# Performance work log

Hardware: AMD Instinct MI355X
Metric: run time of the kernel (lower is better)

Reference implementation:

```python
"""Two layers of a hybrid autoregressive decoder trunk with four parallel causal token mixers.

Inputs: x (BATCH, SEQ, D_MODEL) float32, positions (BATCH, SEQ) int32, plus per-layer
parameters stacked on a leading DEPTH axis. Output: (BATCH, SEQ, D_MODEL).

Per layer:
  h = RMSNorm(x); proj = h @ W_in  (one combined projection, columns partitioned among mixers)
  o_A = NSA(compressed + selected top-k + sliding window)   (B,S,256)
  o_B = S5 complex-diagonal SSM + GLU                        (B,S,256)
  o_C = gated DeltaNet (short conv, per-head decay, chunked)  (B,S,256)
  o_D = stick-breaking attention                             (B,S,256)
  x = x + W_out( sum_m sigmoid(g_m(h)) * (o_m @ P_m) )
  x = x + SwiGLU(RMSNorm(x))
"""
import math
import jax
import jax.numpy as jnp
from jax import lax
import numpy as np

D_MODEL = 1024
BATCH = 8
SEQ = 4096
DEPTH = 2

HEAD_DIM = 64
ROT_DIM = HEAD_DIM // 4
ROPE_THETA = 500000.0
NORM_EPS = 1e-6
Q_BLOCK = 128
NEG_INF = -1e30
FORCED = 1e9

NSA_HEADS = 4
NSA_CMP_LEN = 32
NSA_CMP_STRIDE = 16
NSA_CMP_HIDDEN = 256
NSA_SLC_LEN = 64
NSA_TOPK = 16
NSA_WINDOW = 512
NSA_W = NSA_HEADS * HEAD_DIM

S5_GROUPS = 16
S5_GROUP_CH = 16
S5_W = S5_GROUPS * S5_GROUP_CH
S5_STATE = 64

GDN_HEADS = 4
GDN_CONV = 4
GDN_CHUNK = 64
GDN_W = GDN_HEADS * HEAD_DIM

SB_HEADS = 4
SB_W = SB_HEADS * HEAD_DIM

N_BRANCH = 4
BRANCH_W = NSA_W
D_FF = 256 * math.ceil(8 * D_MODEL / (3 * 256))

IN_SPLITS = (NSA_W, 6 * HEAD_DIM, 3 * NSA_HEADS, S5_W, 3 * GDN_W, GDN_HEADS, GDN_HEADS, GDN_W, 3 * SB_W, N_BRANCH * D_MODEL)
D_IN = sum(IN_SPLITS)
IN_OFFSETS = tuple(int(v) for v in np.cumsum(IN_SPLITS)[:-1])


def rms_norm(x, w):
    xf = x.astype(jnp.float32)
    y = xf * lax.rsqrt(jnp.mean(xf * xf, axis=-1, keepdims=True) + NORM_EPS)
    return (y * w.astype(jnp.float32)).astype(x.dtype)


def l2norm(x):
    return x * lax.rsqrt(jnp.sum(x * x, axis=-1, keepdims=True) + NORM_EPS)


def rope_tables(positions):
    half = ROT_DIM // 2
    inv_freq = ROPE_THETA ** (-jnp.arange(half, dtype=jnp.float32) / half)
    ang = positions.astype(jnp.float32)[..., None] * inv_freq
    return jnp.cos(ang), jnp.sin(ang)


def apply_rope(x, cos, sin):
    half = ROT_DIM // 2
    x1, x2, rest = x[..., :half], x[..., half:ROT_DIM], x[..., ROT_DIM:]
    return jnp.concatenate([x1 * cos - x2 * sin, x2 * cos + x1 * sin, rest], axis=-1).astype(x.dtype)


def masked_softmax(s, mask):
    s = jnp.where(mask, s, NEG_INF)
    m = jnp.max(s, axis=-1, keepdims=True)
    p = jnp.where(mask, jnp.exp(s - m), 0.0)
    return p / jnp.maximum(jnp.sum(p, axis=-1, keepdims=True), 1e-30)


def causal_depthwise_conv(x, w):
    k = w.shape[0]
    return lax.conv_general_dilated(x, w[:, None, :], window_strides=(1,), padding=[(k - 1, 0)],
                                    dimension_numbers=('NWC', 'WIO', 'NWC'), feature_group_count=x.shape[-1])


def nsa_mixer(q, kv, gate_logits, cos, sin, q_norm, k_norm, cmp_pos, ck_w1, ck_w2, cv_w1, cv_w2):
    B_, S_ = q.shape[:2]
    f32 = jnp.float32
    scale = HEAD_DIM ** -0.5
    q = rms_norm(q.reshape(B_, S_, NSA_HEADS, HEAD_DIM), q_norm)
    q_rot = apply_rope(q, cos[:, :, None], sin[:, :, None])
    k_c, v_c, k_s, v_s, k_w, v_w = jnp.split(kv, 6, axis=-1)
    n_cmp = (S_ - NSA_CMP_LEN) // NSA_CMP_STRIDE + 1
    cmp_start = jnp.arange(n_cmp) * NSA_CMP_STRIDE
    cmp_idx = cmp_start[:, None] + jnp.arange(NSA_CMP_LEN)[None, :]

    def compress(t, pos, w1, w2):
        blocks = (t[:, cmp_idx] + pos).reshape(B_, n_cmp, NSA_CMP_LEN * HEAD_DIM)
        return jax.nn.gelu(blocks @ w1) @ w2

    kc = rms_norm(compress(k_c, cmp_pos[0], ck_w1, ck_w2), k_norm[0])
    vc = compress(v_c, cmp_pos[1], cv_w1, cv_w2).astype(f32)
    cmp_end = cmp_start + NSA_CMP_LEN - 1
    n_slc = S_ // NSA_SLC_LEN
    top_n = min(NSA_TOPK, n_slc)
    slc_start = jnp.arange(n_slc) * NSA_SLC_LEN
    overlap = ((cmp_start[:, None] < slc_start[None, :] + NSA_SLC_LEN)
               & (cmp_start[:, None] + NSA_CMP_LEN > slc_start[None, :])).astype(f32)
    ks_blk = apply_rope(rms_norm(k_s, k_norm[1]), cos, sin).reshape(B_, n_slc, NSA_SLC_LEN, HEAD_DIM)
    vs_blk = v_s.reshape(B_, n_slc, NSA_SLC_LEN, HEAD_DIM)
    pad = ((0, 0), (NSA_WINDOW, 0), (0, 0))
    kw = jnp.pad(apply_rope(rms_norm(k_w, k_norm[2]), cos, sin), pad)
    vw = jnp.pad(v_w, pad)
    gates = jax.nn.sigmoid(gate_logits.astype(f32)).reshape(B_, S_, NSA_HEADS, 3)
    b_idx = jnp.arange(B_)[:, None, None]
    within = jnp.arange(NSA_SLC_LEN)

    def block(c):
        t0 = c * Q_BLOCK
        t = t0 + jnp.arange(Q_BLOCK)
        qb = lax.dynamic_slice_in_dim(q, t0, Q_BLOCK, axis=1)
        qrb = lax.dynamic_slice_in_dim(q_rot, t0, Q_BLOCK, axis=1)
        gb = lax.dynamic_slice_in_dim(gates, t0, Q_BLOCK, axis=1)
        s_c = jnp.einsum('bqhd,bnd->bhqn', qb, kc, preferred_element_type=f32) * scale
        p_c = masked_softmax(s_c, cmp_end[None, :] <= t[:, None])
        o_c = jnp.einsum('bhqn,bnd->bqhd', p_c, vc)
        imp = jnp.einsum('bhqn,nj->bqj', p_c, overlap)
        forced = (slc_start[None, :] == ((t // NSA_SLC_LEN) * NSA_SLC_LEN)[:, None]) | (slc_start[None, :] == 0)
        imp = jnp.where(forced, FORCED, jnp.where(slc_start[None, :] <= t[:, None], imp, NEG_INF))
        _, sel = lax.top_k(imp, top_n)
        kg = ks_blk[b_idx, sel].reshape(B_, Q_BLOCK, top_n * NSA_SLC_LEN, HEAD_DIM)
        vg = vs_blk[b_idx, sel].reshape(B_, Q_BLOCK, top_n * NSA_SLC_LEN, HEAD_DIM).astype(f32)
        kpos = (sel[..., None] * NSA_SLC_LEN + within).reshape(B_, Q_BLOCK, top_n * NSA_SLC_LEN)
        s_s = jnp.einsum('bqhd,bqkd->bhqk', qrb, kg, preferred_element_type=f32) * scale
        p_s = masked_softmax(s_s, (kpos <= t[None, :, None])[:, None])
        o_s = jnp.einsum('bhqk,bqkd->bqhd', p_s, vg)
        kwb = lax.dynamic_slice_in_dim(kw, t0, Q_BLOCK + NSA_WINDOW, axis=1)
        vwb = lax.dynamic_slice_in_dim(vw, t0, Q_BLOCK + NSA_WINDOW, axis=1).astype(f32)
        wpos = t0 - NSA_WINDOW + jnp.arange(Q_BLOCK + NSA_WINDOW)
        diff = t[:, None] - wpos[None, :]
        wmask = (diff >= 0) & (diff < NSA_WINDOW) & (wpos[None, :] >= 0)
        s_w = jnp.einsum('bqhd,bkd->bhqk', qrb, kwb, preferred_element_type=f32) * scale
        p_w = masked_softmax(s_w, wmask)
        o_w = jnp.einsum('bhqk,bkd->bqhd', p_w, vwb)
        return gb[..., 0:1] * o_c + gb[..., 1:2] * o_s + gb[..., 2:3] * o_w

    out = lax.map(block, jnp.arange(S_ // Q_BLOCK))
    return jnp.moveaxis(out, 0, 1).reshape(B_, S_, NSA_W).astype(q.dtype)


def s5_mixer(u, lam_re, lam_im, log_dt, b_re, b_im, c_re, c_im, d_skip, glu_w):
    B_, S_ = u.shape[:2]
    f32 = jnp.float32
    uf = u.astype(f32).reshape(B_, S_, S5_GROUPS, S5_GROUP_CH)
    dt = jnp.exp(log_dt.astype(f32))[:, None]
    lr, li = lam_re.astype(f32), lam_im.astype(f32)
    mag = jnp.exp(lr * dt)
    ab_re, ab_im = mag * jnp.cos(li * dt), mag * jnp.sin(li * dt)
    den = lr * lr + li * li
    f_re = ((ab_re - 1.0) * lr + ab_im * li) / den
    f_im = (ab_im * lr - (ab_re - 1.0) * li) / den
    br, bi = b_re.astype(f32), b_im.astype(f32)
    bb_re = f_re[..., None] * br - f_im[..., None] * bi
    bb_im = f_re[..., None] * bi + f_im[..., None] * br
    bu_re = jnp.einsum('bsgc,gpc->bsgp', uf, bb_re)
    bu_im = jnp.einsum('bsgc,gpc->bsgp', uf, bb_im)
    a_re = jnp.broadcast_to(ab_re, bu_re.shape)
    a_im = jnp.broadcast_to(ab_im, bu_im.shape)

    def combine(e1, e2):
        a1r, a1i, b1r, b1i = e1
        a2r, a2i, b2r, b2i = e2
        return (a2r * a1r - a2i * a1i, a2r * a1i + a2i * a1r,
                a2r * b1r - a2i * b1i + b2r, a2r * b1i + a2i * b1r + b2i)

    _, _, x_re, x_im = lax.associative_scan(combine, (a_re, a_im, bu_re, bu_im), axis=1)
    y = (jnp.einsum('gcp,bsgp->bsgc', c_re.astype(f32), x_re)
         - jnp.einsum('gcp,bsgp->bsgc', c_im.astype(f32), x_im)
         + d_skip.astype(f32).reshape(S5_GROUPS, S5_GROUP_CH) * uf)
    y = jax.nn.gelu(y.reshape(B_, S_, S5_W))
    z = y @ glu_w.astype(f32)
    return (z[..., :S5_W] * jax.nn.sigmoid(z[..., S5_W:])).astype(u.dtype)


def chunk_gated_delta_rule(q, k, v, g, beta):
    B_, S_, H, d = q.shape
    C = GDN_CHUNK
    N = S_ // C

    def to_chunks(t):
        return jnp.moveaxis(t.reshape((B_, N, C, H) + t.shape[3:]), 3, 2)

    q, k, v, g, beta = [to_chunks(t) for t in (q, k, v, g, beta)]
    G = jnp.cumsum(g, axis=-1)
    tril = jnp.tril(jnp.ones((C, C), dtype=bool))
    strict = jnp.tril(jnp.ones((C, C), dtype=bool), -1)
    decay = jnp.where(tril, jnp.exp(jnp.where(tril, G[..., :, None] - G[..., None, :], 0.0)), 0.0)
    kb = k * beta[..., None]
    vb = v * beta[..., None]
    L = jnp.where(strict, jnp.einsum('bnhid,bnhjd->bnhij', kb, k) * decay, 0.0)
    eye = jnp.eye(C, dtype=L.dtype)
    T = lax.linalg.triangular_solve(eye + L, jnp.broadcast_to(eye, L.shape), left_side=True,
                                    lower=True, unit_diagonal=True)
    u = jnp.einsum('bnhij,bnhjd->bnhid', T, vb)
    w = jnp.einsum('bnhij,bnhjd->bnhid', T, kb * jnp.exp(G)[..., None])
    a_intra = jnp.where(tril, jnp.einsum('bnhid,bnhjd->bnhij', q, k) * decay, 0.0)
    q_dec = q * jnp.exp(G)[..., None]
    k_dec = k * jnp.exp(G[..., -1:] - G)[..., None]
    g_last = jnp.exp(G[..., -1])

    def step(state, xs):
        u_i, w_i, a_i, qd_i, kd_i, gl_i = xs
        v_new = u_i - jnp.einsum('bhcd,bhde->bhce', w_i, state)
        o = jnp.einsum('bhcd,bhde->bhce', qd_i, state) + jnp.einsum('bhij,bhje->bhie', a_i, v_new)
        state = state * gl_i[..., None, None] + jnp.einsum('bhcd,bhce->bhde', kd_i, v_new)
        return state, o

    xs = tuple(jnp.moveaxis(t, 1, 0) for t in (u, w, a_intra, q_dec, k_dec, g_last))
    state0 = jnp.zeros((B_, H, d, v.shape[-1]), dtype=q.dtype)
    _, o = lax.scan(step, state0, xs)
    return o.transpose(1, 0, 3, 2, 4).reshape(B_, S_, H, v.shape[-1])


def gdn_mixer(qkv, a_in, b_in, z, conv_w, a_log, dt_bias, o_norm):
    B_, S_ = qkv.shape[:2]
    f32 = jnp.float32
    act = jax.nn.silu(causal_depthwise_conv(qkv, conv_w))
    q, k, v = [t.reshape(B_, S_, GDN_HEADS, HEAD_DIM).astype(f32) for t in jnp.split(act, 3, axis=-1)]
    q = l2norm(q) * HEAD_DIM ** -0.5
    k = l2norm(k)
    beta = jax.nn.sigmoid(b_in.astype(f32))
    g = -jnp.exp(a_log.astype(f32)) * jax.nn.softplus(a_in.astype(f32) + dt_bias.astype(f32))
    o = chunk_gated_delta_rule(q, k, v, g, beta)
    o = rms_norm(o, o_norm) * jax.nn.silu(z.astype(f32).reshape(B_, S_, GDN_HEADS, HEAD_DIM))
    return o.reshape(B_, S_, GDN_W).astype(qkv.dtype)


def stickbreaking_mixer(qkv):
    B_, S_ = qkv.shape[:2]
    f32 = jnp.float32
    q, k, v = [t.reshape(B_, S_, SB_HEADS, HEAD_DIM) for t in jnp.split(qkv, 3, axis=-1)]
    scale = HEAD_DIM ** -0.5
    outs = []
    for c in range(S_ // Q_BLOCK):
        t0 = c * Q_BLOCK
        n_k = t0 + Q_BLOCK
        z = jnp.einsum('bqhd,bkhd->bhqk', q[:, t0:n_k], k[:, :n_k], preferred_element_type=f32) * scale
        t = t0 + jnp.arange(Q_BLOCK)
        mask = jnp.arange(n_k)[None, :] < t[:, None]
        log_nb = jnp.where(mask, -jax.nn.softplus(z), 0.0)
        after = lax.cumsum(log_nb, axis=3, reverse=True) - log_nb
        weights = jnp.where(mask, jnp.exp(jax.nn.log_sigmoid(z) + after), 0.0)
        outs.append(jnp.einsum('bhqk,bkhd->bqhd', weights, v[:, :n_k].astype(f32)))
    return jnp.concatenate(outs, axis=1).reshape(B_, S_, SB_W).astype(qkv.dtype)


def swiglu_ffn(x, w_gate, w_up, w_down):
    return (jax.nn.silu(x @ w_gate) * (x @ w_up)) @ w_down


def setup_inputs(seed: int = 0) -> dict:
    key = jax.random.key(seed)
    keys = iter(jax.random.split(key, 40))
    f32 = jnp.float32
    L = DEPTH

    def nrm(shape, scale):
        return jax.random.normal(next(keys), shape, f32) * scale

    def gain(shape):
        return 1.0 + nrm(shape, 0.05)

    def unif(shape, lo, hi):
        return jax.random.uniform(next(keys), shape, f32, minval=lo, maxval=hi)

    x = nrm((BATCH, SEQ, D_MODEL), 1.0)
    positions = (jnp.arange(SEQ, dtype=jnp.int32)[None, :]
                 + jax.random.randint(next(keys), (BATCH, 1), 0, 1024, dtype=jnp.int32))
    dt_g = jnp.exp(unif((L, GDN_HEADS), math.log(1e-3), math.log(1e-1)))
    return {
        'x': x,
        'positions': positions,
        'attn_norm': gain((L, D_MODEL)),
        'w_in': nrm((L, D_MODEL, D_IN), D_MODEL ** -0.5),
        'nsa_q_norm': gain((L, HEAD_DIM)),
        'nsa_k_norm': gain((L, 3, HEAD_DIM)),
        'nsa_cmp_pos': nrm((L, 2, NSA_CMP_LEN, HEAD_DIM), 0.1),
        'nsa_cmp_k_w1': nrm((L, NSA_CMP_LEN * HEAD_DIM, NSA_CMP_HIDDEN), (NSA_CMP_LEN * HEAD_DIM) ** -0.5),
        'nsa_cmp_k_w2': nrm((L, NSA_CMP_HIDDEN, HEAD_DIM), NSA_CMP_HIDDEN ** -0.5),
        'nsa_cmp_v_w1': nrm((L, NSA_CMP_LEN * HEAD_DIM, NSA_CMP_HIDDEN), (NSA_CMP_LEN * HEAD_DIM) ** -0.5),
        'nsa_cmp_v_w2': nrm((L, NSA_CMP_HIDDEN, HEAD_DIM), NSA_CMP_HIDDEN ** -0.5),
        's5_lam_re': -0.5 + nrm((L, S5_GROUPS, S5_STATE), 0.01),
        's5_lam_im': math.pi * jnp.arange(S5_STATE, dtype=f32) + nrm((L, S5_GROUPS, S5_STATE), 0.01),
        's5_log_dt': unif((L, S5_GROUPS), math.log(1e-3), math.log(1e-1)),
        's5_b_re': nrm((L, S5_GROUPS, S5_STATE, S5_GROUP_CH), (2 * S5_GROUP_CH) ** -0.5),
        's5_b_im': nrm((L, S5_GROUPS, S5_STATE, S5_GROUP_CH), (2 * S5_GROUP_CH) ** -0.5),
        's5_c_re': nrm((L, S5_GROUPS, S5_GROUP_CH, S5_STATE), (2 * S5_STATE) ** -0.5),
        's5_c_im': nrm((L, S5_GROUPS, S5_GROUP_CH, S5_STATE), (2 * S5_STATE) ** -0.5),
        's5_d': nrm((L, S5_W), 1.0),
        's5_glu_w': nrm((L, S5_W, 2 * S5_W), S5_W ** -0.5),
        'gdn_conv_w': nrm((L, GDN_CONV, 3 * GDN_W), GDN_CONV ** -0.5),
        'gdn_a_log': jnp.log(unif((L, GDN_HEADS), 1.0, 16.0)),
        'gdn_dt_bias': dt_g + jnp.log(-jnp.expm1(-dt_g)),
        'gdn_o_norm': gain((L, HEAD_DIM)),
        'w_branch': nrm((L, N_BRANCH, BRANCH_W, D_MODEL), BRANCH_W ** -0.5),
        'w_out': nrm((L, D_MODEL, D_MODEL), D_MODEL ** -0.5),
        'ffn_norm': gain((L, D_MODEL)),
        'w_gate': nrm((L, D_MODEL, D_FF), D_MODEL ** -0.5),
        'w_up': nrm((L, D_MODEL, D_FF), D_MODEL ** -0.5),
        'w_down': nrm((L, D_FF, D_MODEL), D_FF ** -0.5),
    }


def reference(x, positions, attn_norm, w_in, nsa_q_norm, nsa_k_norm, nsa_cmp_pos, nsa_cmp_k_w1, nsa_cmp_k_w2,
              nsa_cmp_v_w1, nsa_cmp_v_w2, s5_lam_re, s5_lam_im, s5_log_dt, s5_b_re, s5_b_im, s5_c_re, s5_c_im,
              s5_d, s5_glu_w, gdn_conv_w, gdn_a_log, gdn_dt_bias, gdn_o_norm, w_branch, w_out, ffn_norm,
              w_gate, w_up, w_down):
    B_, S_, _ = x.shape
    cos, sin = rope_tables(positions)
    for l in range(DEPTH):
        h = rms_norm(x, attn_norm[l])
        proj = h @ w_in[l]
        (nsa_q, nsa_kv, nsa_g, s5_u, gdn_qkv, gdn_a, gdn_b, gdn_z, sb_qkv,
         merge_logits) = jnp.split(proj, IN_OFFSETS, axis=-1)
        o_nsa = nsa_mixer(nsa_q, nsa_kv, nsa_g, cos, sin, nsa_q_norm[l], nsa_k_norm[l], nsa_cmp_pos[l],
                          nsa_cmp_k_w1[l], nsa_cmp_k_w2[l], nsa_cmp_v_w1[l], nsa_cmp_v_w2[l])
        o_s5 = s5_mixer(s5_u, s5_lam_re[l], s5_lam_im[l], s5_log_dt[l], s5_b_re[l], s5_b_im[l],
                        s5_c_re[l], s5_c_im[l], s5_d[l], s5_glu_w[l])
        o_gdn = gdn_mixer(gdn_qkv, gdn_a, gdn_b, gdn_z, gdn_conv_w[l], gdn_a_log[l], gdn_dt_bias[l], gdn_o_norm[l])
        o_sb = stickbreaking_mixer(sb_qkv)
        gates = jax.nn.sigmoid(merge_logits.astype(jnp.float32)).reshape(B_, S_, N_BRANCH, D_MODEL).astype(x.dtype)
        merged = jnp.zeros_like(x)
        for m, o_m in enumerate((o_nsa, o_s5, o_gdn, o_sb)):
            merged = merged + gates[:, :, m] * (o_m @ w_branch[l, m])
        x = x + merged @ w_out[l]
        x = x + swiglu_ffn(rms_norm(x, ffn_norm[l]), w_gate[l], w_up[l], w_down[l])
    return x
```

## Files before the change

### kernel.hip

```cpp
#include <hip/hip_runtime.h>
#include <hip/hip_cooperative_groups.h>
#include <cstdio>
namespace cg = cooperative_groups;

typedef unsigned short u16;
typedef unsigned long long u64;
typedef __attribute__((ext_vector_type(8))) short bf16x8;
typedef __attribute__((ext_vector_type(4))) short s16x4;
typedef __attribute__((ext_vector_type(4))) float f32x4;
#define DI __device__ __forceinline__

constexpr int NB = 8, SEQ = 4096, T_ = NB * SEQ, DM = 1024, DIN = 6804, PW = 2816, DFF = 2816;
constexpr int P_Q = 0, P_KV = 256, P_S5U = 640, P_GQKV = 896, P_GZ = 1664, P_SB = 1920, P_NG = 2688, P_GA = 2700, P_GB = 2704;
constexpr float EPS = 1e-6f;
constexpr size_t MiB = 1024ull * 1024ull;
constexpr size_t WS_H = 0, WS_PROJ = 64 * MiB, WS_OM = 240 * MiB, WS_MERGED = 304 * MiB,
                 WS_GQ = 304 * MiB, WS_GK = 320 * MiB, WS_GU = 336 * MiB, WS_GW = 352 * MiB, WS_GA = 368 * MiB,
                 WS_QR = 384 * MiB, WS_OC = 400 * MiB, WS_OW = 416 * MiB, WS_Y5 = 432 * MiB,
                 WS_GG = 448 * MiB, WS_SEL = 449 * MiB, WS_COS = 450 * MiB, WS_SIN = 451 * MiB,
                 WS_ENDS = 452 * MiB, WS_CARRY = 456 * MiB, WS_KC = 460 * MiB, WS_VC = 461 * MiB, WS_HID = 462 * MiB,
                 WS_CNT = 464 * MiB, WS_W = 465 * MiB, WS_CBIAS = 449 * MiB + 512 * 1024;
constexpr size_t WT_IN = 0, WT_G = WT_IN + 2816ull * 1024 * 2, WT_BR = WT_G + 4096ull * 1024 * 2, WT_OUT = WT_BR + 4096ull * 256 * 2,
                 WT_GU = WT_OUT + 1024ull * 1024 * 2, WT_D = WT_GU + 5632ull * 1024 * 2, WT_GLU = WT_D + 1024ull * 2816 * 2,
                 WT_C1 = WT_GLU + 512ull * 256 * 2, WT_C2 = WT_C1 + 512ull * 2048 * 2, WT_END = WT_C2 + 128ull * 256 * 2;
constexpr int NPHASE = 22;
#define XCD_STATIC_LOOP(NPER, BODY) { \
    unsigned c0_ = cnt[900], c1_ = cnt[901], c2_ = cnt[902], c3_ = cnt[903], c4_ = cnt[904], c5_ = cnt[905], c6_ = cnt[906], c7_ = cnt[907]; \
    const bool ok_ = c0_ && c1_ && c2_ && c3_ && c4_ && c5_ && c6_ && c7_; \
    const unsigned mine_ = xcd == 0 ? c0_ : xcd == 1 ? c1_ : xcd == 2 ? c2_ : xcd == 3 ? c3_ : xcd == 4 ? c4_ : xcd == 5 ? c5_ : xcd == 6 ? c6_ : c7_; \
    const int start_ = ok_ ? xcd * (NPER) + xrank : (int)blockIdx.x, end_ = ok_ ? (xcd + 1) * (NPER) : 8 * (NPER), step_ = ok_ ? (int)mine_ : (int)gridDim.x; \
    for (int it = start_; it < end_; it += step_) { BODY; } }
#ifndef PROBE_DUP
#define PROBE_DUP 0
#endif
#ifndef LB2
#define LB2 2
#endif
#ifndef PHASE_MASK
#define PHASE_MASK 0x7ff
#endif

struct Params {
  const float* in[30];
  float* out;
  unsigned char* ws;
  int ph_lo, ph_hi;
};


DI int TID() { int t = threadIdx.x; asm volatile("" : "+v"(t)); return t; }
DI unsigned char* WSP(const Params& P) { size_t z = 0; asm volatile("" : "+s"(z)); return P.ws + z; }
DI const float* PIN(const Params& P, int i) { asm volatile("" : "+s"(i)); return P.in[i]; }
DI u16 f2bf(float x) { unsigned u = __float_as_uint(x); u += 0x7fffu + ((u >> 16) & 1u); return (u16)(u >> 16); }
DI float bf2f(u16 h) { return __uint_as_float(((unsigned)h) << 16); }
DI unsigned pk2(float a, float b) { return (unsigned)f2bf(a) | ((unsigned)f2bf(b) << 16); }
DI float wave_sum(float v) {
#pragma unroll
  for (int o = 1; o < 64; o <<= 1) v += __shfl_xor(v, o);
  return v;
}
DI float sigmoidf_(float x) { return 1.f / (1.f + __expf(-x)); }
DI float siluf_(float x) { return x * sigmoidf_(x); }
DI float softplusf_(float x) { return fmaxf(x, 0.f) + log1pf(__expf(-fabsf(x))); }
DI float gelu_tanh(float x) {
  float u = 0.7978845608028654f * (x + 0.044715f * x * x * x);
  float t = 1.f - 2.f / (__expf(2.f * u) + 1.f);
  return 0.5f * x * (1.f + t);
}
DI void sincos_d(double x, double& s, double& c) {
  const double TWO_PI = 6.283185307179586476925287, INV = 0.15915494309189533576888;
  double n = rint(x * INV);
  double r = x - n * TWO_PI;
  double r2 = r * r, term = 1.0, cs = 1.0, ss = 1.0;
#pragma unroll
  for (int k = 1; k <= 14; ++k) { term *= r2 * (-1.0 / (double)((2 * k - 1) * (2 * k))); cs += term; }
  term = 1.0;
#pragma unroll
  for (int k = 1; k <= 14; ++k) { term *= r2 * (-1.0 / (double)((2 * k) * (2 * k + 1))); ss += term; }
  s = r * ss; c = cs;
}
DI int next_item(unsigned* cnt, int* s_item) {
  __syncthreads();
  if (TID() == 0) *s_item = (int)atomicAdd(cnt, 1u);
  __syncthreads();
  return *s_item;
}
DI int next_tile_xcd(unsigned* cnt8, int n_per_xcd, int xcd, int* s_item) {
  asm volatile("" : "+s"(xcd));
  __syncthreads();
  if (threadIdx.x == 0) {
    int res = -1;
    for (int a = 0; a < 8; ++a) {
      int qq = (xcd + a) & 7;
      unsigned v = atomicAdd(cnt8 + qq, 1u);
      if (v < (unsigned)n_per_xcd) { res = qq * n_per_xcd + (int)v; break; }
    }
    *s_item = res;
  }
  __syncthreads();
  return *s_item;
}
DI void tile_from_q(int it, int numN, int& mt, int& nt) {
  const int per = 32 * numN, q = it / per, i = it % per, g = i / (8 * numN), rem = i % (8 * numN);
  nt = rem >> 3; mt = 32 * q + 8 * g + (rem & 7);
}
DI int proj_src_col(int pc) {
  if (pc < 640) return pc;
  if (pc < 1664) return pc + 12;
  if (pc < 2688) return pc + 20;
  if (pc < 2700) return pc - 2688 + 640;
  if (pc < 2708) return pc - 2700 + 1676;
  return pc;
}

DI uint4 addpos8(uint4 v, const float* pp) {
  uint4 o;
  o.x = pk2(bf2f((u16)(v.x & 0xffff)) + pp[0], bf2f((u16)(v.x >> 16)) + pp[1]);
  o.y = pk2(bf2f((u16)(v.y & 0xffff)) + pp[2], bf2f((u16)(v.y >> 16)) + pp[3]);
  o.z = pk2(bf2f((u16)(v.z & 0xffff)) + pp[4], bf2f((u16)(v.z >> 16)) + pp[5]);
  o.w = pk2(bf2f((u16)(v.w & 0xffff)) + pp[6], bf2f((u16)(v.w >> 16)) + pp[7]);
  return o;
}
template <int NTW>
DI void gemm2(f32x4 (&acc)[4][NTW], const u16* __restrict__ arow, long a_kstep, const float* __restrict__ apos,
              const u16* __restrict__ brow, int K, u16* sA, u16* sB) {
  constexpr int BN = 32 * NTW, BV = BN / 32, LS = 80;
  const int tid = TID(), lane = tid & 63, w = tid >> 6, r16 = lane & 15, quad = lane >> 4;
  const int wm = w >> 1, wn = w & 1;
  u16* sa_st = sA + (tid >> 1) * LS + (tid & 1) * 32;
  u16* sb_st = (BN == 128) ? (sB + (tid >> 1) * LS + (tid & 1) * 32) : (sB + (tid >> 2) * LS + (tid & 3) * 16);
  uint4 pa0, pa1, pa2, pa3, pb0, pb1, pb2, pb3;
  uint4 qa0, qa1, qa2, qa3, qb0, qb1, qb2, qb3;
  pb2 = make_uint4(0, 0, 0, 0); pb3 = pb2; qb2 = pb2; qb3 = pb2;
#define G2_LOAD(KT, a0, a1, a2, a3, b0, b1, b2, b3) { const uint4* pa_ = (const uint4*)(arow + (long)(KT) * a_kstep); \
    a0 = pa_[0]; a1 = pa_[1]; a2 = pa_[2]; a3 = pa_[3]; \
    if (apos) { const float* pp_ = apos + (KT) * 64 + (tid & 1) * 32; \
      a0 = addpos8(a0, pp_); a1 = addpos8(a1, pp_ + 8); a2 = addpos8(a2, pp_ + 16); a3 = addpos8(a3, pp_ + 24); } \
    const uint4* pb_ = (const uint4*)(brow + (long)(KT) * 64); \
    b0 = pb_[0]; b1 = pb_[1]; if (BV == 4) { b2 = pb_[2]; b3 = pb_[3]; } }
#define G2_STORE(a0, a1, a2, a3, b0, b1, b2, b3) { \
    ((uint4*)sa_st)[0] = a0; ((uint4*)sa_st)[1] = a1; ((uint4*)sa_st)[2] = a2; ((uint4*)sa_st)[3] = a3; \
    ((uint4*)sb_st)[0] = b0; ((uint4*)sb_st)[1] = b1; if (BV == 4) { ((uint4*)sb_st)[2] = b2; ((uint4*)sb_st)[3] = b3; } }
#define G2_COMPUTE() { _Pragma("unroll") for (int ks = 0; ks < 2; ++ks) { \
      bf16x8 af[4], bg[NTW]; \
      _Pragma("unroll") for (int mi = 0; mi < 4; ++mi) af[mi] = *(const bf16x8*)(sA + (wm * 64 + 16 * mi + r16) * LS + ks * 32 + quad * 8); \
      _Pragma("unroll") for (int ni = 0; ni < NTW; ++ni) bg[ni] = *(const bf16x8*)(sB + (wn * (BN / 2) + 16 * ni + r16) * LS + ks * 32 + quad * 8); \
      _Pragma("unroll") for (int mi = 0; mi < 4; ++mi) \
        _Pragma("unroll") for (int ni = 0; ni < NTW; ++ni) acc[mi][ni] = __builtin_amdgcn_mfma_f32_16x16x32_bf16(af[mi], bg[ni], acc[mi][ni], 0, 0, 0); } }
#pragma unroll
  for (int mi = 0; mi < 4; ++mi)
#pragma unroll
    for (int ni = 0; ni < NTW; ++ni) acc[mi][ni] = (f32x4){0.f, 0.f, 0.f, 0.f};
  const int nk = K >> 6;
  G2_LOAD(0, pa0, pa1, pa2, pa3, pb0, pb1, pb2, pb3)
  G2_LOAD(1, qa0, qa1, qa2, qa3, qb0, qb1, qb2, qb3)
#pragma unroll 1
  for (int kt = 0; kt < nk; kt += 2) {
    __syncthreads();
    G2_STORE(pa0, pa1, pa2, pa3, pb0, pb1, pb2, pb3)
    __syncthreads();
    if (kt + 2 < nk) G2_LOAD(kt + 2, pa0, pa1, pa2, pa3, pb0, pb1, pb2, pb3)
    G2_COMPUTE()
    __syncthreads();
    G2_STORE(qa0, qa1, qa2, qa3, qb0, qb1, qb2, qb3)
    __syncthreads();
    if (kt + 3 < nk) G2_LOAD(kt + 3, qa0, qa1, qa2, qa3, qb0, qb1, qb2, qb3)
    G2_COMPUTE()
  }
#undef G2_LOAD
#undef G2_STORE
#undef G2_COMPUTE
}
DI void g3_rowpiece(int tid, int q, bool n64, int& row, int& pc) {
  const int w = tid >> 6, lane = tid & 63, chunk = n64 ? (2 * w + q) : (4 * w + q);
  row = 8 * chunk + (lane >> 3);
  pc = (lane & 7) ^ ((row >> 1) & 7);
}
DI const u16* g3_ptr(const u16* base, long ld, int tid, int q, bool n64) {
  int row, pc; g3_rowpiece(tid, q, n64, row, pc);
  return base + (long)row * ld + pc * 8;
}
template <int NTW, bool LEAN = false>
DI void gemm3(f32x4 (&acc)[4][NTW], const u16* ap0, const u16* ap1, const u16* ap2, const u16* ap3, long a_kstep,
              const u16* bp0, const u16* bp1, const u16* bp2, const u16* bp3, int K, u16* sbase, long a16 = 0, long b16 = 0) {
  constexpr int BN = 32 * NTW, STAGE = 16384;
  const int tid = TID(), lane = tid & 63, w = tid >> 6, r16 = lane & 15, quad = lane >> 4;
  const int wm = w >> 1, wn = w & 1;
  const int sz = (r16 >> 1) & 7;
  const int wu = __builtin_amdgcn_readfirstlane(w);
#define G3_GLDS(GP, LOFF) asm volatile("s_mov_b32 m0, %1\n\ts_nop 0\n\tglobal_load_lds_dwordx4 %0, off" :: "v"(GP), "s"(LOFF) : "memory", "m0")
  const unsigned lds0 = (unsigned)(size_t)sbase;
#define G3_ISSUE(KT) { const unsigned st_ = lds0 + (((KT) & 1) ? STAGE * 2 : 0); const long ka_ = (long)(KT) * a_kstep, kb_ = (long)(KT) * 64; \
    if (BN == 128) { \
      const unsigned la_ = __builtin_amdgcn_readfirstlane(st_ + wu * 4096u); \
      G3_GLDS(ap0 + ka_, la_); G3_GLDS(ap1 + ka_, la_ + 1024u); \
      if (a16) { G3_GLDS(ap0 + (ka_ + a16), la_ + 2048u); G3_GLDS(ap1 + (ka_ + a16), la_ + 3072u); } else { G3_GLDS(ap2 + ka_, la_ + 2048u); G3_GLDS(ap3 + ka_, la_ + 3072u); } \
      G3_GLDS(bp0 + kb_, la_ + 16384u); G3_GLDS(bp1 + kb_, la_ + 17408u); \
      if (b16) { G3_GLDS(bp0 + (kb_ + b16), la_ + 18432u); G3_GLDS(bp1 + (kb_ + b16), la_ + 19456u); } else { G3_GLDS(bp2 + kb_, la_ + 18432u); G3_GLDS(bp3 + kb_, la_ + 19456u); } \
    } else { \
      const unsigned la_ = __builtin_amdgcn_readfirstlane(st_ + wu * 4096u); \
      const unsigned lb_ = __builtin_amdgcn_readfirstlane(st_ + 16384u + wu * 2048u); \
      G3_GLDS(ap0 + ka_, la_); G3_GLDS(ap1 + ka_, la_ + 1024u); G3_GLDS(ap2 + ka_, la_ + 2048u); G3_GLDS(ap3 + ka_, la_ + 3072u); \
      G3_GLDS(bp0 + kb_, lb_); G3_GLDS(bp1 + kb_, lb_ + 1024u); \
    } }
#pragma unroll
  for (int mi = 0; mi < 4; ++mi)
#pragma unroll
    for (int ni = 0; ni < NTW; ++ni) acc[mi][ni] = (f32x4){0.f, 0.f, 0.f, 0.f};
  const int nk = K >> 6;
  __syncthreads();
  G3_ISSUE(0)
#pragma unroll 1
  for (int kt = 0; kt < nk; ++kt) {
    asm volatile("s_waitcnt vmcnt(0) lgkmcnt(0)" ::: "memory");
    __builtin_amdgcn_s_barrier();
    asm volatile("" ::: "memory");
    if (kt + 1 < nk) G3_ISSUE(kt + 1)
    const u16* sAs = sbase + (kt & 1) * STAGE;
    const u16* sBs = sAs + 8192;
#pragma unroll 1
    for (int ks = 0; ks < (LEAN ? 2 : 0); ++ks) {
      const int pcol = ((ks * 4 + quad) ^ sz) * 8;
      bf16x8 af[4];
#pragma unroll
      for (int mi = 0; mi < 4; ++mi) af[mi] = *(const bf16x8*)(sAs + (wm * 64 + 16 * mi + r16) * 64 + pcol);
#pragma unroll
      for (int ni = 0; ni < NTW; ++ni) {
        bf16x8 b1 = *(const bf16x8*)(sBs + (wn * (BN / 2) + 16 * ni + r16) * 64 + pcol);
#pragma unroll
        for (int mi = 0; mi < 4; ++mi) acc[mi][ni] = __builtin_amdgcn_mfma_f32_16x16x32_bf16(af[mi], b1, acc[mi][ni], 0, 0, 0);
      }
    }
#pragma unroll
    for (int ks = 0; ks < (LEAN ? 0 : 2); ++ks) {
      const int pcol = ((ks * 4 + quad) ^ sz) * 8;
      bf16x8 af[4], bg[NTW];
#pragma unroll
      for (int mi = 0; mi < 4; ++mi) af[mi] = *(const bf16x8*)(sAs + (wm * 64 + 16 * mi + r16) * 64 + pcol);
#pragma unroll
      for (int ni = 0; ni < NTW; ++ni) bg[ni] = *(const bf16x8*)(sBs + (wn * (BN / 2) + 16 * ni + r16) * 64 + pcol);
#pragma unroll
      for (int mi = 0; mi < 4; ++mi)
#pragma unroll
        for (int ni = 0; ni < NTW; ++ni) acc[mi][ni] = __builtin_amdgcn_mfma_f32_16x16x32_bf16(af[mi], bg[ni], acc[mi][ni], 0, 0, 0);
    }
  }
#undef G3_ISSUE
#undef G3_GLDS
}
DI int g5_sw(int row) { const int q = (row >> 2) & 3; return (q == 0) ? 0 : (q == 1) ? 2 : (q == 2) ? 3 : 1; }
DI void gemm5(f32x4 (&acc)[8][4], const u16* Abase, long lda, const u16* Bbase, long ldb, int K, u16* sbase) {
  const int tid = TID(), lane = tid & 63, w = tid >> 6, r16 = lane & 15, quad = lane >> 4;
  const int wm = w >> 1, wn = w & 1;
  const int lrow = lane >> 2, pcs = ((lane & 3) ^ g5_sw(lrow)) * 8;
  const u16* ap = Abase + (long)(64 * w + lrow) * lda + pcs;
  const u16* bp = Bbase + (long)(32 * w + lrow) * ldb + pcs;
  const long a16 = 16 * lda, b16 = 16 * ldb;
  const int pcol = (quad ^ g5_sw(r16)) * 8;
  const unsigned lds0 = (unsigned)(size_t)sbase;
  const unsigned la0 = __builtin_amdgcn_readfirstlane(lds0 + (unsigned)w * 4096u);
  const unsigned lb0 = __builtin_amdgcn_readfirstlane(lds0 + 16384u + (unsigned)w * 2048u);
#define G5_GLDS(GP, LOFF) asm volatile("s_mov_b32 m0, %1\n\ts_nop 0\n\tglobal_load_lds_dwordx4 %0, off" :: "v"(GP), "s"(LOFF) : "memory", "m0")
#define G5_ISSUE(KT) { const unsigned so_ = ((KT) & 1) ? 24576u : 0u; const long ko_ = (long)(KT) * 32; \
    G5_GLDS(ap + ko_, la0 + so_); G5_GLDS(ap + (ko_ + a16), la0 + so_ + 1024u); G5_GLDS(ap + (ko_ + 2 * a16), la0 + so_ + 2048u); G5_GLDS(ap + (ko_ + 3 * a16), la0 + so_ + 3072u); \
    G5_GLDS(bp + ko_, lb0 + so_); G5_GLDS(bp + (ko_ + b16), lb0 + so_ + 1024u); }
#pragma unroll
  for (int mi = 0; mi < 8; ++mi)
#pragma unroll
    for (int ni = 0; ni < 4; ++ni) acc[mi][ni] = (f32x4){0.f, 0.f, 0.f, 0.f};
  const int nk = K >> 5;
  __syncthreads();
  G5_ISSUE(0)
#pragma unroll 1
  for (int kt = 0; kt < nk; ++kt) {
    asm volatile("s_waitcnt vmcnt(0) lgkmcnt(0)" ::: "memory");
    __builtin_amdgcn_s_barrier();
    asm volatile("" ::: "memory");
    if (kt + 1 < nk) G5_ISSUE(kt + 1)
    const u16* sAs = sbase + (kt & 1) * 12288;
    const u16* sBs = sAs + 8192;
    bf16x8 bg[4];
#pragma unroll
    for (int ni = 0; ni < 4; ++ni) bg[ni] = *(const bf16x8*)(sBs + (wn * 64 + 16 * ni + r16) * 32 + pcol);
#pragma unroll
    for (int mi = 0; mi < 8; ++mi) {
      const bf16x8 af = *(const bf16x8*)(sAs + (wm * 128 + 16 * mi + r16) * 32 + pcol);
#pragma unroll
      for (int ni = 0; ni < 4; ++ni) acc[mi][ni] = __builtin_amdgcn_mfma_f32_16x16x32_bf16(af, bg[ni], acc[mi][ni], 0, 0, 0);
    }
  }
#undef G5_GLDS
#undef G5_ISSUE
}
DI void tile_from_q256(int it, int numN, int& mt, int& nt) {
  const int per = 16 * numN, q = it / per, i = it % per, g = i / (4 * numN), rem = i % (4 * numN);
  nt = rem >> 2; mt = 16 * q + 4 * g + (rem & 3);
}
template <int NCOLS>
DI void store_tile_bf16(const u16* sC, u16* gdst, long ld, int rows_valid) {
  constexpr int CPR = NCOLS / 8, LS = NCOLS + 8;
  const int tid = TID();
#pragma unroll
  for (int q = 0; q < (128 * CPR) / 256; ++q) {
    const int c = tid + 256 * q, row = c / CPR, ch = c % CPR;
    if (row < rows_valid) *(uint4*)(gdst + (long)row * ld + ch * 8) = *(const uint4*)(sC + row * LS + ch * 8);
  }
}
DI int pair_col(int np, int& which) {
  const int nt = np >> 7, c = np & 127, wn = c >> 6, ni = (c >> 4) & 3, r = c & 15;
  which = ni >> 1;
  return nt * 64 + wn * 32 + (ni & 1) * 16 + r;
}
DI const float* conv_colptr(const Params& P, int l, int mat, int np, long& ld) {
  int which;
  switch (mat) {
    case 0: ld = DIN; return PIN(P, 3) + (long)l * DM * DIN + proj_src_col(np);
    case 1: ld = DIN; return PIN(P, 3) + (long)l * DM * DIN + 2708 + np;
    case 2: ld = DM; return PIN(P, 24) + ((long)(l * 4 + (np >> 10)) * 256) * DM + (np & 1023);
    case 3: ld = DM; return PIN(P, 25) + (long)l * DM * DM + np;
    case 4: { int o = pair_col(np, which); ld = DFF; return (which ? PIN(P, 28) : PIN(P, 27)) + (long)l * DM * DFF + o; }
    case 5: ld = DM; return PIN(P, 29) + (long)l * DFF * DM + np;
    case 6: { int o = pair_col(np, which); ld = 512; return PIN(P, 19) + (long)l * 256 * 512 + which * 256 + o; }
    case 7: ld = 256; return PIN(P, (np >> 8) ? 9 : 7) + (long)l * 2048 * 256 + (np & 255);
    default: ld = 64; return PIN(P, (np >> 6) ? 10 : 8) + (long)l * 256 * 64 + (np & 63);
  }
}
DI void phase_convert(const Params& P, int l, float* lds) {
  const int tid = TID();
  if (blockIdx.x < 64) {
    const int kv = blockIdx.x >> 5, ks = blockIdx.x & 31;
    const float* pos = PIN(P, 6) + (long)(l * 2 + kv) * 2048 + ks * 64;
    const float* w1 = PIN(P, kv ? 9 : 7) + (long)l * 2048 * 256 + (long)ks * 64 * 256 + tid;
    float a = 0.f;
#pragma unroll 8
    for (int k = 0; k < 64; ++k) a += pos[k] * w1[(long)k * 256];
    ((float*)(WSP(P) + WS_CBIAS))[(kv * 32 + ks) * 256 + tid] = a;
  }
  const int NB_[9] = {44, 64, 64, 16, 88, 16, 8, 8, 2};
  const int KB_[9] = {16, 16, 4, 16, 16, 44, 4, 32, 4};
  const size_t OFF_[9] = {WT_IN, WT_G, WT_BR, WT_OUT, WT_GU, WT_D, WT_GLU, WT_C1, WT_C2};
  for (int it = blockIdx.x; it < 4648; it += gridDim.x) {
    int r = it, mat = 0, nbk = 0, kbk = 0; size_t off = 0;
#pragma unroll
    for (int q = 0; q < 9; ++q) { int n = NB_[q] * KB_[q]; if (r >= 0 && r < n) { mat = q; nbk = NB_[q]; kbk = KB_[q]; off = OFF_[q]; r -= 100000; } else if (r >= 0) r -= n; }
    r += 100000;
    const int nb = r / kbk, kb = r % kbk, K = kbk * 64;
    (void)nbk;
    __syncthreads();
    {
      const int n = tid & 63;
      long ld; const float* cp = conv_colptr(P, l, mat, nb * 64 + n, ld);
#pragma unroll 4
      for (int q = 0; q < 16; ++q) { int k = (tid >> 6) + 4 * q; lds[n * 65 + k] = cp[(long)(kb * 64 + k) * ld]; }
    }
    __syncthreads();
    u16* dst = (u16*)(WSP(P) + WS_W + off);
#pragma unroll
    for (int q = 0; q < 2; ++q) {
      int c = tid + 256 * q, n = c >> 3, k8 = (c & 7) * 8;
      const float* sp = lds + n * 65 + k8;
      uint4 v; v.x = pk2(sp[0], sp[1]); v.y = pk2(sp[2], sp[3]); v.z = pk2(sp[4], sp[5]); v.w = pk2(sp[6], sp[7]);
      *(uint4*)(dst + (long)(nb * 64 + n) * K + kb * 64 + k8) = v;
    }
  }
}

DI void st_mma(f32x4 (&st)[4], const u16* sK, const bf16x8 (&bq)[2], int lane) {
  const int r = lane & 15, quad = lane >> 4;
#pragma unroll
  for (int mt = 0; mt < 4; ++mt) {
    f32x4 a = {0.f, 0.f, 0.f, 0.f};
#pragma unroll
    for (int ks = 0; ks < 2; ++ks) {
      bf16x8 kf = *(const bf16x8*)(sK + (16 * mt + r) * 72 + ks * 32 + quad * 8);
      a = __builtin_amdgcn_mfma_f32_16x16x32_bf16(kf, bq[ks], a, 0, 0, 0);
    }
    st[mt] = a;
  }
}
DI void pv_mma(f32x4 (&ot)[4], const u16* sVt, const f32x4 (&p)[4], int lane) {
  const int r = lane & 15, quad = lane >> 4;
#pragma unroll
  for (int ks = 0; ks < 2; ++ks) {
    uint4 pu;
    pu.x = pk2(p[2 * ks][0], p[2 * ks][1]); pu.y = pk2(p[2 * ks][2], p[2 * ks][3]);
    pu.z = pk2(p[2 * ks + 1][0], p[2 * ks + 1][1]); pu.w = pk2(p[2 * ks + 1][2], p[2 * ks + 1][3]);
    bf16x8 pb = __builtin_bit_cast(bf16x8, pu);
#pragma unroll
    for (int dt = 0; dt < 4; ++dt) {
      const u16* vrow = sVt + (16 * dt + r) * 72;
      s16x4 lo = *(const s16x4*)(vrow + ((32 * ks + 4 * quad) ^ (16 * dt)));
      s16x4 hi = *(const s16x4*)(vrow + ((32 * ks + 16 + 4 * quad) ^ (16 * dt)));
      bf16x8 vf = __builtin_shufflevector(lo, hi, 0, 1, 2, 3, 4, 5, 6, 7);
      ot[dt] = __builtin_amdgcn_mfma_f32_16x16x32_bf16(vf, pb, ot[dt], 0, 0, 0);
    }
  }
}
DI void load_tile(u16* dst, const u16* src, long ld) {
  const int tid = TID();
#pragma unroll
  for (int i = 0; i < 2; ++i) {
    int c = tid + 256 * i, row = c >> 3, ch = c & 7;
    uint4 v = *(const uint4*)(src + (long)row * ld + ch * 8);
    *(uint4*)(dst + row * 72 + ch * 8) = v;
  }
}
DI void load_tile_T(u16* dst, const u16* src, long ld) {
  const int tid = TID();
#pragma unroll
  for (int i = 0; i < 2; ++i) {
    int c = tid + 256 * i, row = c >> 3, ch = c & 7;
    uint4 v = *(const uint4*)(src + (long)row * ld + ch * 8);
    const unsigned* vv = (const unsigned*)&v;
#pragma unroll
    for (int q = 0; q < 4; ++q) {
      dst[(ch * 8 + 2 * q) * 72 + row] = (u16)(vv[q] & 0xffff);
      dst[(ch * 8 + 2 * q + 1) * 72 + row] = (u16)(vv[q] >> 16);
    }
  }
}
DI void load_q_nsa(u16* dst, const u16* src, long ld) {
  const int tid = TID();
#pragma unroll
  for (int i = 0; i < 2; ++i) {
    int c = tid + 256 * i, row = c >> 3, ch = c & 7;
    uint4 v = *(const uint4*)(src + (long)(row & 15) * ld + (row >> 4) * 64 + ch * 8);
    *(uint4*)(dst + row * 72 + ch * 8) = v;
  }
}
DI void load_qfrag(bf16x8 (&bq)[2], const u16* sQ, int w, int lane) {
  const int r = lane & 15, quad = lane >> 4;
  bq[0] = *(const bf16x8*)(sQ + (16 * w + r) * 72 + quad * 8);
  bq[1] = *(const bf16x8*)(sQ + (16 * w + r) * 72 + 32 + quad * 8);
}
DI float quad_max(float v) { v = fmaxf(v, __shfl_xor(v, 16)); v = fmaxf(v, __shfl_xor(v, 32)); return v; }
DI float quad_sum(float v) { v += __shfl_xor(v, 16); v += __shfl_xor(v, 32); return v; }

DI void softmax_tile(f32x4 (&st)[4], const bool (&msk)[4][4], float& m, float& l, f32x4 (&ot)[4]) {
  float tm = -1e30f;
#pragma unroll
  for (int mt = 0; mt < 4; ++mt)
#pragma unroll
    for (int j = 0; j < 4; ++j) { float s = st[mt][j] * 0.125f; st[mt][j] = s; if (msk[mt][j]) tm = fmaxf(tm, s); }
  tm = quad_max(tm);
  float mn = fmaxf(m, tm);
  float alpha = __expf(m - mn);
  float ps = 0.f;
#pragma unroll
  for (int mt = 0; mt < 4; ++mt)
#pragma unroll
    for (int j = 0; j < 4; ++j) { float p = msk[mt][j] ? __expf(st[mt][j] - mn) : 0.f; st[mt][j] = p; ps += p; }
  l = l * alpha + ps;
  m = mn;
#pragma unroll
  for (int dt = 0; dt < 4; ++dt)
#pragma unroll
    for (int j = 0; j < 4; ++j) ot[dt][j] *= alpha;
}

DI void phase_rmsnorm(const float* __restrict__ x, const float* __restrict__ wgt, u16* __restrict__ H) {
  const int lane = TID() & 63, w = TID() >> 6;
  const int gw = blockIdx.x * 4 + w, nw = gridDim.x * 4;
  for (int row = gw; row < T_; row += nw) {
    const float4* xr = (const float4*)(x + (long)row * DM);
    float4 v[4]; float s = 0.f;
#pragma unroll
    for (int j = 0; j < 4; ++j) { v[j] = xr[lane + 64 * j]; s += v[j].x * v[j].x + v[j].y * v[j].y + v[j].z * v[j].z + v[j].w * v[j].w; }
    s = wave_sum(s);
    float r = rsqrtf(s * (1.f / DM) + EPS);
#pragma unroll
    for (int j = 0; j < 4; ++j) {
      float4 g = ((const float4*)wgt)[lane + 64 * j];
      uint2 o; o.x = pk2(v[j].x * r * g.x, v[j].y * r * g.y); o.y = pk2(v[j].z * r * g.z, v[j].w * r * g.w);
      *(uint2*)(H + (long)row * DM + (lane + 64 * j) * 4) = o;
    }
  }
}
DI void phase_rope_table(const int* __restrict__ positions, float* __restrict__ COS, float* __restrict__ SIN) {
  const float invf[8] = {1.0f, 0.1939227432012558f, 0.03760603070259094f, 0.007292664609849453f,
                         0.0014142135623842478f, 0.00027424818836152554f, 5.3182957344688475e-05f, 1.0313385246263351e-05f};
  for (int idx = blockIdx.x * 256 + TID(); idx < T_ * 8; idx += gridDim.x * 256) {
    int i = idx & 7;
    float f = invf[0];
#pragma unroll
    for (int q = 1; q < 8; ++q) f = (i == q) ? invf[q] : f;
    float ang = (float)positions[idx >> 3] * f;
    double s, c; sincos_d((double)ang, s, c);
    COS[idx] = (float)c; SIN[idx] = (float)s;
  }
}

struct S5Coef { float ar, ai; float bbr[16], bbi[16]; };
DI void s5_coef(const Params& P, int l, int g, int p, S5Coef& C) {
  float dt = expf(PIN(P, 13)[l * 16 + g]);
  float lr = PIN(P, 11)[(l * 16 + g) * 64 + p], li = PIN(P, 12)[(l * 16 + g) * 64 + p];
  float mag = expf(lr * dt);
  double s, c; sincos_d((double)(li * dt), s, c);
  C.ar = mag * (float)c; C.ai = mag * (float)s;
  float den = lr * lr + li * li;
  float fr = ((C.ar - 1.f) * lr + C.ai * li) / den;
  float fi = (C.ai * lr - (C.ar - 1.f) * li) / den;
  const float* br = PIN(P, 14) + ((long)(l * 16 + g) * 64 + p) * 16;
  const float* bi = PIN(P, 15) + ((long)(l * 16 + g) * 64 + p) * 16;
#pragma unroll
  for (int c2 = 0; c2 < 16; ++c2) {
    float b_r = br[c2], b_i = bi[c2];
    C.bbr[c2] = fr * b_r - fi * b_i;
    C.bbi[c2] = fr * b_i + fi * b_r;
  }
}
DI void s5_load_u(float* su, const u16* PROJ, int b, int chunk, int g, int lane) {
  const u16* src = PROJ + ((long)(b * SEQ + chunk * 64 + lane)) * PW + P_S5U + g * 16;
  uint4 v0 = ((const uint4*)src)[0], v1 = ((const uint4*)src)[1];
  const unsigned* a = (const unsigned*)&v0; const unsigned* c = (const unsigned*)&v1;
  float* d = su + lane * 16;
#pragma unroll
  for (int q = 0; q < 4; ++q) { d[2 * q] = bf2f((u16)(a[q] & 0xffff)); d[2 * q + 1] = bf2f((u16)(a[q] >> 16)); }
#pragma unroll
  for (int q = 0; q < 4; ++q) { d[8 + 2 * q] = bf2f((u16)(c[q] & 0xffff)); d[8 + 2 * q + 1] = bf2f((u16)(c[q] >> 16)); }
}

DI void s5_pass1_item(const Params& P, int l, int it, float* lds) {
  const int lane = TID() & 63, w = TID() >> 6;
  const int gq = it & 3, chunk = (it >> 2) & 63, b = it >> 8;
  const int g = gq * 4 + w;
  const u16* PROJ = (const u16*)(WSP(P) + WS_PROJ);
  float* su = lds + w * 1024;
  S5Coef C; s5_coef(P, l, g, lane, C);
  s5_load_u(su, PROJ, b, chunk, g, lane);
  __syncthreads();
  float xr = 0.f, xi = 0.f;
#pragma unroll 4
  for (int t = 0; t < 64; ++t) {
    const f32x4* up = (const f32x4*)(su + t * 16);
    float br = 0.f, bi = 0.f;
#pragma unroll
    for (int q = 0; q < 4; ++q) {
      f32x4 u = up[q];
#pragma unroll
      for (int e = 0; e < 4; ++e) { br += u[e] * C.bbr[4 * q + e]; bi += u[e] * C.bbi[4 * q + e]; }
    }
    float nr = C.ar * xr - C.ai * xi + br;
    float ni = C.ar * xi + C.ai * xr + bi;
    xr = nr; xi = ni;
  }
  float2* ENDS = (float2*)(WSP(P) + WS_ENDS);
  ENDS[((long)(b * 64 + chunk) * 16 + g) * 64 + lane] = make_float2(xr, xi);
}

DI void s5_carry_item(const Params& P, int l, int it) {
  const int idx = it * 256 + TID();
  const int b = idx >> 10, gp = idx & 1023, g = gp >> 6, p = gp & 63;
  float dt = expf(PIN(P, 13)[l * 16 + g]);
  float lr = PIN(P, 11)[(l * 16 + g) * 64 + p], li = PIN(P, 12)[(l * 16 + g) * 64 + p];
  float mag = expf(lr * dt * 64.f);
  double s, c; sincos_d((double)(li * dt) * 64.0, s, c);
  float ar = mag * (float)c, ai = mag * (float)s;
  const float2* ENDS = (const float2*)(WSP(P) + WS_ENDS);
  float2* CARRY = (float2*)(WSP(P) + WS_CARRY);
  float xr = 0.f, xi = 0.f;
  for (int ch = 0; ch < 64; ++ch) {
    long o = ((long)(b * 64 + ch) * 16 + g) * 64 + p;
    CARRY[o] = make_float2(xr, xi);
    float2 e = ENDS[o];
    float nr = ar * xr - ai * xi + e.x;
    float ni = ar * xi + ai * xr + e.y;
    xr = nr; xi = ni;
  }
}

DI void s5_pass2_item(const Params& P, int l, int it, float* lds) {
  const int lane = TID() & 63, w = TID() >> 6, r16 = lane & 15, quad = lane >> 4;
  const int gq = it & 3, chunk = (it >> 2) & 63, b = it >> 8;
  const int g = gq * 4 + w;
  const u16* PROJ = (const u16*)(WSP(P) + WS_PROJ);
  u16* Y5 = (u16*)(WSP(P) + WS_Y5);
  float* su = lds + w * 1024;
  u16* sX = (u16*)(lds + 4096) + w * (32 * 136);
  S5Coef C; s5_coef(P, l, g, lane, C);
  bf16x8 bfr[4];
#pragma unroll
  for (int ks = 0; ks < 4; ++ks) {
    const float* src = PIN(P, (ks < 2) ? 16 : 17) + ((long)(l * 16 + g) * 16 + r16) * 64 + (ks & 1) * 32 + quad * 8;
    const float4 v0 = ((const float4*)src)[0], v1 = ((const float4*)src)[1];
    const float sg = (ks < 2) ? 1.f : -1.f;
    uint4 pu; pu.x = pk2(sg * v0.x, sg * v0.y); pu.y = pk2(sg * v0.z, sg * v0.w); pu.z = pk2(sg * v1.x, sg * v1.y); pu.w = pk2(sg * v1.z, sg * v1.w);
    bfr[ks] = __builtin_bit_cast(bf16x8, pu);
  }
  const float dsk = PIN(P, 18)[l * 256 + g * 16 + r16];
  s5_load_u(su, PROJ, b, chunk, g, lane);
  __syncthreads();
  const float2 c0 = ((const float2*)(WSP(P) + WS_CARRY))[((long)(b * 64 + chunk) * 16 + g) * 64 + lane];
  float xr = c0.x, xi = c0.y;
  for (int half = 0; half < 2; ++half) {
#pragma unroll 4
    for (int tt = 0; tt < 32; ++tt) {
      const int t = half * 32 + tt;
      const f32x4* up = (const f32x4*)(su + t * 16);
      float br0 = 0.f, bi0 = 0.f, br1 = 0.f, bi1 = 0.f;
#pragma unroll
      for (int q = 0; q < 4; ++q) {
        f32x4 u = up[q];
        br0 += u[0] * C.bbr[4 * q + 0]; bi0 += u[0] * C.bbi[4 * q + 0];
        br1 += u[1] * C.bbr[4 * q + 1]; bi1 += u[1] * C.bbi[4 * q + 1];
        br0 += u[2] * C.bbr[4 * q + 2]; bi0 += u[2] * C.bbi[4 * q + 2];
        br1 += u[3] * C.bbr[4 * q + 3]; bi1 += u[3] * C.bbi[4 * q + 3];
      }
      const float nr = C.ar * xr - C.ai * xi + (br0 + br1);
      const float ni = C.ar * xi + C.ai * xr + (bi0 + bi1);
      xr = nr; xi = ni;
      sX[tt * 136 + lane] = f2bf(xr);
      sX[tt * 136 + 64 + lane] = f2bf(xi);
    }
    __syncthreads();
#pragma unroll
    for (int mt = 0; mt < 2; ++mt) {
      f32x4 acc = {0.f, 0.f, 0.f, 0.f};
#pragma unroll
      for (int ks = 0; ks < 4; ++ks) {
        const bf16x8 af = *(const bf16x8*)(sX + (16 * mt + r16) * 136 + ks * 32 + quad * 8);
        acc = __builtin_amdgcn_mfma_f32_16x16x32_bf16(af, bfr[ks], acc, 0, 0, 0);
      }
#pragma unroll
      for (int j = 0; j < 4; ++j) {
        const int t = half * 32 + 16 * mt + 4 * quad + j;
        const float y = acc[j] + dsk * su[t * 16 + r16];
        Y5[((long)(b * SEQ + chunk * 64 + t)) * 256 + g * 16 + r16] = f2bf(gelu_tanh(y));
      }
    }
    __syncthreads();
  }
}

DI void nsa_prep_item(const Params& P, int l, int it) {
  const int lane = TID() & 63, w = TID() >> 6;
  u16* PROJ = (u16*)(WSP(P) + WS_PROJ);
  u16* QR = (u16*)(WSP(P) + WS_QR);
  const float* COS = (const float*)(WSP(P) + WS_COS);
  const float* SIN = (const float*)(WSP(P) + WS_SIN);
  for (int tt = 0; tt < 4; ++tt) {
    const long t = (long)it * 16 + w * 4 + tt;
    const float cs = COS[t * 8 + (lane & 7)], sn = SIN[t * 8 + (lane & 7)];
#pragma unroll
    for (int g = 0; g < 6; ++g) {
      const int col = (g < 4) ? (P_Q + g * 64) : (g == 4 ? P_KV + 128 : P_KV + 256);
      const float wg = (g < 4) ? PIN(P, 4)[l * 64 + lane] : PIN(P, 5)[(l * 3 + (g - 3)) * 64 + lane];
      u16* ptr = PROJ + t * PW + col + lane;
      float v = bf2f(*ptr);
      float ss = wave_sum(v * v);
      float y = v * rsqrtf(ss * (1.f / 64.f) + EPS) * wg;
      float pr = __shfl_xor(y, 8);
      float rot = (lane < 8) ? (y * cs - pr * sn) : ((lane < 16) ? (y * cs + pr * sn) : y);
      if (g < 4) { *ptr = f2bf(y); QR[t * 256 + g * 64 + lane] = f2bf(rot); }
      else *ptr = f2bf(rot);
    }
  }
}

DI void cmp1_tile(const Params& P, int l, int ct, u16* sA, u16* sB) {
  const int tid = TID(), lane = tid & 63, w = tid >> 6, r16 = lane & 15, quad = lane >> 4, wm = w >> 1, wn = w & 1;
  const int kv = ct >> 5, mt = (ct >> 1) & 15, nt = ct & 1;
  const u16* PROJ = (const u16*)(WSP(P) + WS_PROJ);
  u16* HID = (u16*)(WSP(P) + WS_HID);
  const u16* apq[4];
#pragma unroll
  for (int q = 0; q < 4; ++q) {
    int row, pc; g3_rowpiece(tid, q, false, row, pc);
    int gr = mt * 128 + row; if (gr > 2039) gr = 2039;
    const int b = gr / 255, n = gr % 255;
    apq[q] = PROJ + ((long)(b * SEQ + 16 * n)) * PW + P_KV + kv * 64 + pc * 8;
  }
  const u16* Bb = (const u16*)(WSP(P) + WS_W + WT_C1) + ((long)(kv * 256 + nt * 128)) * 2048;
  f32x4 acc[4][4];
  gemm3<4>(acc, apq[0], apq[1], apq[2], apq[3], PW,
           g3_ptr(Bb, 2048, tid, 0, false), g3_ptr(Bb, 2048, tid, 1, false), g3_ptr(Bb, 2048, tid, 2, false), g3_ptr(Bb, 2048, tid, 3, false), 2048, sA);
  {
    const float* PART = (const float*)(WSP(P) + WS_CBIAS) + (long)kv * 32 * 256;
#pragma unroll
    for (int ni = 0; ni < 4; ++ni) {
      const int col = nt * 128 + wn * 64 + 16 * ni + r16;
      float bsum = 0.f;
      for (int sl = 0; sl < 32; ++sl) bsum += PART[sl * 256 + col];
#pragma unroll
      for (int mi = 0; mi < 4; ++mi)
#pragma unroll
        for (int j = 0; j < 4; ++j) acc[mi][ni][j] += bsum;
    }
  }
  __syncthreads();
#pragma unroll
  for (int mi = 0; mi < 4; ++mi)
#pragma unroll
    for (int ni = 0; ni < 4; ++ni)
#pragma unroll
      for (int j = 0; j < 4; ++j) sA[(wm * 64 + 16 * mi + 4 * quad + j) * 136 + wn * 64 + 16 * ni + r16] = f2bf(gelu_tanh(acc[mi][ni][j]));
  __syncthreads();
  store_tile_bf16<128>(sA, HID + ((long)kv * 2048 + mt * 128) * 256 + nt * 128, 256, 2040 - mt * 128);
}
DI void cmp2_tile(const Params& P, int l, int ct, u16* sA, u16* sB, float* sSS) {
  const int tid = TID(), lane = tid & 63, w = tid >> 6, r16 = lane & 15, quad = lane >> 4, wm = w >> 1, wn = w & 1;
  const int kv = ct >> 4, mt = ct & 15;
  const u16* HID = (const u16*)(WSP(P) + WS_HID);
  u16* OUT = (u16*)(WSP(P) + (kv ? WS_VC : WS_KC));
  const u16* Ab = HID + ((long)kv * 2048 + mt * 128) * 256;
  const u16* Bb = (const u16*)(WSP(P) + WS_W + WT_C2) + (long)kv * 64 * 256;
  f32x4 acc[4][2];
  gemm3<2>(acc, g3_ptr(Ab, 256, tid, 0, false), g3_ptr(Ab, 256, tid, 1, false), g3_ptr(Ab, 256, tid, 2, false), g3_ptr(Ab, 256, tid, 3, false), 64,
           g3_ptr(Bb, 256, tid, 0, true), g3_ptr(Bb, 256, tid, 1, true), nullptr, nullptr, 256, sA);
  __syncthreads();
  if (tid < 128) sSS[tid] = 0.f;
  __syncthreads();
#pragma unroll
  for (int mi = 0; mi < 4; ++mi)
#pragma unroll
    for (int j = 0; j < 4; ++j) {
      float ss = acc[mi][0][j] * acc[mi][0][j] + acc[mi][1][j] * acc[mi][1][j];
      ss += __shfl_xor(ss, 1); ss += __shfl_xor(ss, 2); ss += __shfl_xor(ss, 4); ss += __shfl_xor(ss, 8);
      if (r16 == 0) atomicAdd(&sSS[wm * 64 + 16 * mi + 4 * quad + j], ss);
    }
  __syncthreads();
#pragma unroll
  for (int mi = 0; mi < 4; ++mi)
#pragma unroll
    for (int j = 0; j < 4; ++j) {
      const int rl = wm * 64 + 16 * mi + 4 * quad + j, row = mt * 128 + rl;
      const float sc = (kv == 0) ? rsqrtf(sSS[rl] * (1.f / 64.f) + EPS) : 1.f;
      if (row < 2040) {
        int b = row / 255, n = row % 255;
#pragma unroll
        for (int ni = 0; ni < 2; ++ni) {
          int col = wn * 32 + 16 * ni + r16;
          float v = acc[mi][ni][j] * sc;
          if (kv == 0) v *= PIN(P, 5)[(l * 3 + 0) * 64 + col];
          OUT[((long)(b * 256 + n)) * 64 + col] = f2bf(v);
        }
      }
    }
}

DI void gdn_p1_item(const Params& P, int l, int it, float* lds) {
  const int tid = TID(), lane = tid & 63, w = tid >> 6, r16 = lane & 15, quad = lane >> 4;
  const int chunk = it & 63, h = (it >> 6) & 3, b = it >> 8;
  const long ci = it;
  const u16* PROJ = (const u16*)(WSP(P) + WS_PROJ);
  float* sq = lds;
  float* sk = lds + 64 * 65;
  float* sv = lds + 2 * 64 * 65;
  float* sG = lds + 3 * 64 * 65;
  float* sBeta = sG + 64;
  float* sg = sBeta + 64;
  u16* sQb = (u16*)(sg + 64);
  u16* sKb = sQb + 64 * 72;
  const float* cw = PIN(P, 20) + (long)l * 4 * 768;
  if (tid < 192) {
    const int cp = tid % 96, th = tid / 96;
    const int c0 = 2 * cp, which = c0 >> 6, d = c0 & 63, C = which * 256 + h * 64 + d;
    float w0[4], w1[4];
#pragma unroll
    for (int k = 0; k < 4; ++k) { w0[k] = cw[k * 768 + C]; w1[k] = cw[k * 768 + C + 1]; }
    unsigned v[35];
    const int s0 = chunk * 64 + th * 32 - 3;
    const u16* src = PROJ + ((long)(b * SEQ + s0)) * PW + P_GQKV + C;
#pragma unroll
    for (int k = 0; k < 35; ++k) v[k] = (s0 + k >= 0) ? *(const unsigned*)(src + (long)k * PW) : 0u;
    float* dst = lds + which * 64 * 65 + (th * 32) * 65 + d;
#pragma unroll
    for (int tt = 0; tt < 32; ++tt) {
      float a0 = 0.f, a1 = 0.f;
#pragma unroll
      for (int k = 0; k < 4; ++k) { a0 += w0[k] * bf2f((u16)(v[tt + k] & 0xffff)); a1 += w1[k] * bf2f((u16)(v[tt + k] >> 16)); }
      dst[tt * 65] = siluf_(a0); dst[tt * 65 + 1] = siluf_(a1);
    }
  }
  __syncthreads();
  if (tid < 128) {
    float* base = (tid < 64) ? sq : sk;
    u16* bb = (tid < 64) ? sQb : sKb;
    const int row = tid & 63;
    float ss = 0.f;
#pragma unroll 8
    for (int d = 0; d < 64; ++d) { float x = base[row * 65 + d]; ss += x * x; }
    const float sc = rsqrtf(ss + EPS) * ((tid < 64) ? 0.125f : 1.f);
#pragma unroll 8
    for (int d = 0; d < 64; d += 2) {
      const float x0 = base[row * 65 + d] * sc, x1 = base[row * 65 + d + 1] * sc;
      base[row * 65 + d] = x0; base[row * 65 + d + 1] = x1;
      *(unsigned*)(bb + row * 72 + d) = pk2(x0, x1);
    }
  } else if (tid < 192) {
    const int row = tid - 128;
    const long t = (long)(b * SEQ + chunk * 64 + row);
    const float bl = bf2f(PROJ[t * PW + P_GB + h]);
    const float al = bf2f(PROJ[t * PW + P_GA + h]);
    sBeta[row] = sigmoidf_(bl);
    sg[row] = -expf(PIN(P, 21)[l * 4 + h]) * softplusf_(al + PIN(P, 22)[l * 4 + h]);
  }
  __syncthreads();
  if (tid < 64) {
    float x = sg[tid];
#pragma unroll
    for (int o = 1; o < 64; o <<= 1) { float u = __shfl_up(x, o); if (tid >= o) x += u; }
    sG[tid] = x;
    ((float*)(WSP(P) + WS_GG))[ci * 64 + tid] = x;
  }
  __syncthreads();
  f32x4 lreg[4];
  {
    const f32x4 Gi4 = *(const f32x4*)(sG + 16 * w + 4 * quad);
    const f32x4 Bi4 = *(const f32x4*)(sBeta + 16 * w + 4 * quad);
    u16* GA = (u16*)(WSP(P) + WS_GA) + ci * 4096;
#pragma unroll
    for (int nt = 0; nt < 4; ++nt) {
      f32x4 aq = {0.f, 0.f, 0.f, 0.f}, ak = {0.f, 0.f, 0.f, 0.f};
#pragma unroll
      for (int ks = 0; ks < 2; ++ks) {
        const bf16x8 fq = *(const bf16x8*)(sQb + (16 * w + r16) * 72 + ks * 32 + quad * 8);
        const bf16x8 fk = *(const bf16x8*)(sKb + (16 * w + r16) * 72 + ks * 32 + quad * 8);
        const bf16x8 fb = *(const bf16x8*)(sKb + (16 * nt + r16) * 72 + ks * 32 + quad * 8);
        aq = __builtin_amdgcn_mfma_f32_16x16x32_bf16(fq, fb, aq, 0, 0, 0);
        ak = __builtin_amdgcn_mfma_f32_16x16x32_bf16(fk, fb, ak, 0, 0, 0);
      }
      const int j = 16 * nt + r16;
      const float Gj = sG[j];
#pragma unroll
      for (int jj = 0; jj < 4; ++jj) {
        const int i = 16 * w + 4 * quad + jj;
        const float dec = __expf(Gi4[jj] - Gj);
        GA[i * 64 + j] = f2bf((j <= i) ? aq[jj] * dec : 0.f);
        const float lv = (j < i) ? Bi4[jj] * ak[jj] * dec : 0.f;
        sq[i * 65 + j] = lv;
        lreg[nt][jj] = lv;
      }
    }
  }
  {
    u16* GQ = (u16*)(WSP(P) + WS_GQ) + ci * 4096;
#pragma unroll
    for (int q = 0; q < 2; ++q) { const int c = tid + 256 * q, row = c >> 3, ch = c & 7; *(uint4*)(GQ + row * 64 + ch * 8) = *(const uint4*)(sQb + row * 72 + ch * 8); }
    const int i = tid >> 2, j0 = (tid & 3) * 16;
    u16* GK = (u16*)(WSP(P) + WS_GK) + ci * 4096 + i * 64 + j0;
    unsigned ok[8];
#pragma unroll
    for (int q = 0; q < 8; ++q) ok[q] = pk2(sk[(j0 + 2 * q) * 65 + i], sk[(j0 + 2 * q + 1) * 65 + i]);
    ((uint4*)GK)[0] = make_uint4(ok[0], ok[1], ok[2], ok[3]); ((uint4*)GK)[1] = make_uint4(ok[4], ok[5], ok[6], ok[7]);
  }
  __syncthreads();
  u16* sLb = sQb;
  u16* sXT = sKb;
  {
    const int i = tid >> 2, j0 = (tid & 3) * 16;
    const float bi = sBeta[i], eg = __expf(sG[i]);
#pragma unroll
    for (int jj = 0; jj < 16; ++jj) { sv[i * 65 + j0 + jj] *= bi; sk[i * 65 + j0 + jj] *= bi * eg; }
#pragma unroll
    for (int nt = 0; nt < 4; ++nt)
#pragma unroll
      for (int jj = 0; jj < 4; ++jj) sLb[(16 * w + 4 * quad + jj) * 72 + 16 * nt + r16] = f2bf(lreg[nt][jj]);
  }
  __syncthreads();
#pragma unroll 1
  for (int bi = 0; bi < 4; ++bi) {
    if (tid < 128) {
      float* buf = (tid < 64) ? sv : sk;
      const int col = tid & 63;
      float x[16];
#pragma unroll
      for (int r = 0; r < 16; ++r) {
        float a0 = buf[(16 * bi + r) * 65 + col], a1 = 0.f;
#pragma unroll
        for (int j = 0; j + 1 < r; j += 2) { a0 -= sq[(16 * bi + r) * 65 + 16 * bi + j] * x[j]; a1 -= sq[(16 * bi + r) * 65 + 16 * bi + j + 1] * x[j + 1]; }
        if (r & 1) a0 -= sq[(16 * bi + r) * 65 + 16 * bi + r - 1] * x[r - 1];
        x[r] = a0 + a1;
        buf[(16 * bi + r) * 65 + col] = x[r];
      }
      uint4 p0, p1;
      p0.x = pk2(x[0], x[1]); p0.y = pk2(x[2], x[3]); p0.z = pk2(x[4], x[5]); p0.w = pk2(x[6], x[7]);
      p1.x = pk2(x[8], x[9]); p1.y = pk2(x[10], x[11]); p1.z = pk2(x[12], x[13]); p1.w = pk2(x[14], x[15]);
      *(uint4*)(sXT + tid * 24) = p0; *(uint4*)(sXT + tid * 24 + 8) = p1;
    }
    __syncthreads();
    if (bi < 3) {
#pragma unroll
      for (int q = 0; q < 2; ++q) {
        const int nt = 2 * w + q, colg = 16 * nt + r16;
        bf16x8 bx = *(const bf16x8*)(sXT + colg * 24 + (quad & 1) * 8);
        if (quad >= 2) bx = (bf16x8){0, 0, 0, 0, 0, 0, 0, 0};
        float* buf = (colg < 64) ? sv : sk;
        const int cc = colg & 63;
        for (int bk = bi + 1; bk < 4; ++bk) {
          const bf16x8 al = *(const bf16x8*)(sLb + (16 * bk + r16) * 72 + 16 * bi + quad * 8);
          f32x4 c = {0.f, 0.f, 0.f, 0.f};
          c = __builtin_amdgcn_mfma_f32_16x16x32_bf16(al, bx, c, 0, 0, 0);
#pragma unroll
          for (int jj = 0; jj < 4; ++jj) buf[(16 * bk + 4 * quad + jj) * 65 + cc] -= c[jj];
        }
      }
    }
    __syncthreads();
  }
  {
    const int i = tid >> 2, j0 = (tid & 3) * 16;
    u16* GU = (u16*)(WSP(P) + WS_GU) + ci * 4096 + i * 64 + j0;
    u16* GW = (u16*)(WSP(P) + WS_GW) + ci * 4096 + i * 64 + j0;
    unsigned ou[8], ow[8];
#pragma unroll
    for (int q = 0; q < 8; ++q) {
      ou[q] = pk2(sv[i * 65 + j0 + 2 * q], sv[i * 65 + j0 + 2 * q + 1]);
      ow[q] = pk2(sk[i * 65 + j0 + 2 * q], sk[i * 65 + j0 + 2 * q + 1]);
    }
    ((uint4*)GU)[0] = make_uint4(ou[0], ou[1], ou[2], ou[3]); ((uint4*)GU)[1] = make_uint4(ou[4], ou[5], ou[6], ou[7]);
    ((uint4*)GW)[0] = make_uint4(ow[0], ow[1], ow[2], ow[3]); ((uint4*)GW)[1] = make_uint4(ow[4], ow[5], ow[6], ow[7]);
  }
}

DI void unpack8(const u16* p, float (&o)[8]) {
  uint4 v = *(const uint4*)p;
  o[0] = bf2f((u16)(v.x & 0xffff)); o[1] = bf2f((u16)(v.x >> 16));
  o[2] = bf2f((u16)(v.y & 0xffff)); o[3] = bf2f((u16)(v.y >> 16));
  o[4] = bf2f((u16)(v.z & 0xffff)); o[5] = bf2f((u16)(v.z >> 16));
  o[6] = bf2f((u16)(v.w & 0xffff)); o[7] = bf2f((u16)(v.w >> 16));
}
DI void st_kt(u16* sKt, int c8, int row, uint4 k) {
  sKt[(c8 + 0) * 72 + row] = (u16)(k.x & 0xffff); sKt[(c8 + 1) * 72 + row] = (u16)(k.x >> 16);
  sKt[(c8 + 2) * 72 + row] = (u16)(k.y & 0xffff); sKt[(c8 + 3) * 72 + row] = (u16)(k.y >> 16);
  sKt[(c8 + 4) * 72 + row] = (u16)(k.z & 0xffff); sKt[(c8 + 5) * 72 + row] = (u16)(k.z >> 16);
  sKt[(c8 + 6) * 72 + row] = (u16)(k.w & 0xffff); sKt[(c8 + 7) * 72 + row] = (u16)(k.w >> 16);
}
DI uint2 pack4bf(const f32x4& v) { uint2 r; r.x = pk2(v[0], v[1]); r.y = pk2(v[2], v[3]); return r; }
DI void gdn_p2_item(const Params& P, int it, float* lds) {
  const int tid = TID(), lane = tid & 63, w = tid >> 6, r16 = lane & 15, quad = lane >> 4;
  const int es = it & 3, bh = it >> 2, b = bh >> 2, h = bh & 3;
  u16* sW = (u16*)lds;
  u16* sQ = sW + 64 * 72;
  u16* sAm = sQ + 64 * 72;
  u16* sKt = sAm + 64 * 72;
  u16* sSt = sKt + 64 * 72;
  u16* sVnT = sSt + 16 * 72;
  u16* sVdT = sVnT + 16 * 72;
  float* sG = (float*)(sVdT + 16 * 72);
  const u16* GQ = (const u16*)(WSP(P) + WS_GQ); const u16* GK = (const u16*)(WSP(P) + WS_GK);
  const u16* GU = (const u16*)(WSP(P) + WS_GU); const u16* GW = (const u16*)(WSP(P) + WS_GW);
  const u16* GA = (const u16*)(WSP(P) + WS_GA); const float* GG = (const float*)(WSP(P) + WS_GG);
  u16* ORAW = (u16*)(WSP(P) + WS_OM) + (long)2 * T_ * 256;
  f32x4 S = {0.f, 0.f, 0.f, 0.f};
  const int irow = 16 * w + 4 * quad;
  uint4 rw0, rw1, rq0, rq1, ra0, ra1, rk0, rk1; u16 ru0, ru1, ru2, ru3; float rg = 0.f;
  const int c0 = tid, c1 = tid + 256;
  const long off0 = (c0 >> 3) * 64 + (c0 & 7) * 8, off1 = (c1 >> 3) * 64 + (c1 & 7) * 8;
#define GDN_GLOAD(CH) { long ci_ = (long)bh * 64 + (CH); \
    rw0 = *(const uint4*)(GW + ci_ * 4096 + off0); rw1 = *(const uint4*)(GW + ci_ * 4096 + off1); \
    rq0 = *(const uint4*)(GQ + ci_ * 4096 + off0); rq1 = *(const uint4*)(GQ + ci_ * 4096 + off1); \
    ra0 = *(const uint4*)(GA + ci_ * 4096 + off0); ra1 = *(const uint4*)(GA + ci_ * 4096 + off1); \
    rk0 = *(const uint4*)(GK + ci_ * 4096 + off0); rk1 = *(const uint4*)(GK + ci_ * 4096 + off1); \
    const u16* up_ = GU + ci_ * 4096 + irow * 64 + es * 16 + r16; \
    ru0 = up_[0]; ru1 = up_[64]; ru2 = up_[128]; ru3 = up_[192]; \
    if (tid < 64) rg = GG[ci_ * 64 + tid]; }
  GDN_GLOAD(0)
  for (int ch = 0; ch < 64; ++ch) {
    __syncthreads();
    {
      const int row0 = c0 >> 3, c80 = (c0 & 7) * 8, row1 = c1 >> 3, c81 = (c1 & 7) * 8;
      *(uint4*)(sW + row0 * 72 + c80) = rw0; *(uint4*)(sW + row1 * 72 + c81) = rw1;
      *(uint4*)(sQ + row0 * 72 + c80) = rq0; *(uint4*)(sQ + row1 * 72 + c81) = rq1;
      *(uint4*)(sAm + row0 * 72 + c80) = ra0; *(uint4*)(sAm + row1 * 72 + c81) = ra1;
      *(uint4*)(sKt + row0 * 72 + c80) = rk0; *(uint4*)(sKt + row1 * 72 + c81) = rk1;
    }
    if (tid < 64) sG[tid] = rg;
    *(uint2*)(sSt + r16 * 72 + irow) = pack4bf(S);
    const f32x4 uc = {bf2f(ru0), bf2f(ru1), bf2f(ru2), bf2f(ru3)};
    __syncthreads();
    if (ch + 1 < 64) GDN_GLOAD(ch + 1)
    f32x4 ws = {0.f, 0.f, 0.f, 0.f}, qs = {0.f, 0.f, 0.f, 0.f};
#pragma unroll
    for (int ks = 0; ks < 2; ++ks) {
      const bf16x8 bS = *(const bf16x8*)(sSt + r16 * 72 + ks * 32 + quad * 8);
      const bf16x8 aW = *(const bf16x8*)(sW + (16 * w + r16) * 72 + ks * 32 + quad * 8);
      const bf16x8 aQ = *(const bf16x8*)(sQ + (16 * w + r16) * 72 + ks * 32 + quad * 8);
      ws = __builtin_amdgcn_mfma_f32_16x16x32_bf16(aW, bS, ws, 0, 0, 0);
      qs = __builtin_amdgcn_mfma_f32_16x16x32_bf16(aQ, bS, qs, 0, 0, 0);
    }
    const float Gl = sG[63];
    const f32x4 G4 = *(const f32x4*)(sG + irow);
    f32x4 vn, vd;
#pragma unroll
    for (int j = 0; j < 4; ++j) { vn[j] = uc[j] - ws[j]; vd[j] = vn[j] * __expf(Gl - G4[j]); }
    *(uint2*)(sVnT + r16 * 72 + irow) = pack4bf(vn);
    *(uint2*)(sVdT + r16 * 72 + irow) = pack4bf(vd);
    __syncthreads();
    f32x4 av = {0.f, 0.f, 0.f, 0.f}, kv = {0.f, 0.f, 0.f, 0.f};
#pragma unroll
    for (int ks = 0; ks < 2; ++ks) {
      const bf16x8 bVn = *(const bf16x8*)(sVnT + r16 * 72 + ks * 32 + quad * 8);
      const bf16x8 bVd = *(const bf16x8*)(sVdT + r16 * 72 + ks * 32 + quad * 8);
      const bf16x8 aA = *(const bf16x8*)(sAm + (16 * w + r16) * 72 + ks * 32 + quad * 8);
      const bf16x8 aK = *(const bf16x8*)(sKt + (16 * w + r16) * 72 + ks * 32 + quad * 8);
      av = __builtin_amdgcn_mfma_f32_16x16x32_bf16(aA, bVn, av, 0, 0, 0);
      kv = __builtin_amdgcn_mfma_f32_16x16x32_bf16(aK, bVd, kv, 0, 0, 0);
    }
    {
      u16* op = ORAW + ((long)(b * SEQ + ch * 64 + irow)) * 256 + h * 64 + es * 16 + r16;
#pragma unroll
      for (int j = 0; j < 4; ++j) op[j * 256] = f2bf(__expf(G4[j]) * qs[j] + av[j]);
    }
    const float gl = __expf(Gl);
#pragma unroll
    for (int j = 0; j < 4; ++j) S[j] = S[j] * gl + kv[j];
  }
#undef GDN_GLOAD
}
DI void gdn_post_item(const Params& P, int l, int it) {
  const int lane = TID() & 63, w = TID() >> 6;
  const u16* PROJ = (const u16*)(WSP(P) + WS_PROJ);
  u16* O = (u16*)(WSP(P) + WS_OM) + (long)2 * T_ * 256;
  const float wn = PIN(P, 23)[l * 64 + lane];
#pragma unroll 4
  for (int q = 0; q < 16; ++q) {
    long t = (long)it * 16 + w * 4 + (q >> 2); int h = q & 3;
    float o = bf2f(O[t * 256 + h * 64 + lane]);
    float ss = wave_sum(o * o);
    float y = o * rsqrtf(ss * (1.f / 64.f) + EPS) * wn;
    float z = bf2f(PROJ[t * PW + P_GZ + h * 64 + lane]);
    O[t * 256 + h * 64 + lane] = f2bf(y * siluf_(z));
  }
}

DI void kv_gload(uint4& k0, uint4& k1, uint4& v0, uint4& v1, const u16* ksrc, const u16* vsrc, long ld) {
  const int tid = TID(), r0 = tid >> 3, ch = tid & 7;
  k0 = *(const uint4*)(ksrc + (long)r0 * ld + ch * 8); k1 = *(const uint4*)(ksrc + (long)(r0 + 32) * ld + ch * 8);
  v0 = *(const uint4*)(vsrc + (long)r0 * ld + ch * 8); v1 = *(const uint4*)(vsrc + (long)(r0 + 32) * ld + ch * 8);
}
DI void k_gload(uint4& k0, uint4& k1, const u16* ksrc, long ld) {
  const int tid = TID(), r0 = tid >> 3, ch = tid & 7;
  k0 = *(const uint4*)(ksrc + (long)r0 * ld + ch * 8); k1 = *(const uint4*)(ksrc + (long)(r0 + 32) * ld + ch * 8);
}
DI void k_store(const uint4& k0, const uint4& k1, u16* sK) {
  const int tid = TID(), r0 = tid >> 3, ch = tid & 7;
  *(uint4*)(sK + r0 * 72 + ch * 8) = k0; *(uint4*)(sK + (r0 + 32) * 72 + ch * 8) = k1;
}
DI void kv_store(const uint4& k0, const uint4& k1, const uint4& v0, const uint4& v1, u16* sK, u16* sVt) {
  const int tid = TID(), r0 = tid >> 3, ch = tid & 7;
  *(uint4*)(sK + r0 * 72 + ch * 8) = k0; *(uint4*)(sK + (r0 + 32) * 72 + ch * 8) = k1;
  const int ksw = 16 * (ch >> 1);
  st_kt(sVt, ch * 8, r0 ^ ksw, v0); st_kt(sVt, ch * 8, (r0 + 32) ^ ksw, v1);
}
DI void sb_attn_item(const Params& P, int it, u16* sQ, u16* sK, u16* sVt) {
  const int tid = TID(), lane = tid & 63, w = tid >> 6, r16 = lane & 15, quad = lane >> 4;
  const int qb = 63 - (it >> 5), bh = it & 31, b = bh >> 2, h = bh & 3;
  const u16* PROJ = (const u16*)(WSP(P) + WS_PROJ);
  u16* OUT = (u16*)(WSP(P) + WS_OM) + (long)3 * T_ * 256;
  const long tb = (long)b * SEQ;
  load_tile(sQ, PROJ + (tb + qb * 64) * PW + P_SB + h * 64, PW);
  __syncthreads();
  bf16x8 bq[2]; load_qfrag(bq, sQ, w, lane);
  const int tq = qb * 64 + 16 * w + r16;
  f32x4 ot[4];
#pragma unroll
  for (int dt = 0; dt < 4; ++dt) ot[dt] = (f32x4){0.f, 0.f, 0.f, 0.f};
  float R = 0.f;
  uint4 pk0, pk1, pv0, pv1;
  kv_gload(pk0, pk1, pv0, pv1, PROJ + (tb + qb * 64) * PW + P_SB + 256 + h * 64, PROJ + (tb + qb * 64) * PW + P_SB + 512 + h * 64, PW);
  for (int kb = qb; kb >= 0; --kb) {
    if (__syncthreads_and(R < -104.f)) break;
    kv_store(pk0, pk1, pv0, pv1, sK, sVt);
    __syncthreads();
    if (kb > 0) kv_gload(pk0, pk1, pv0, pv1, PROJ + (tb + (kb - 1) * 64) * PW + P_SB + 256 + h * 64, PROJ + (tb + (kb - 1) * 64) * PW + P_SB + 512 + h * 64, PW);
    f32x4 st[4];
    st_mma(st, sK, bq, lane);
    float gs[4], zz[4][4], x[4][4];
#pragma unroll
    for (int mt = 0; mt < 4; ++mt) {
      float g = 0.f;
#pragma unroll
      for (int j = 0; j < 4; ++j) {
        int s = kb * 64 + 16 * mt + 4 * quad + j;
        float z = st[mt][j] * 0.125f;
        float sp = softplusf_(z);
        bool mk = s < tq;
        x[mt][j] = mk ? -sp : 0.f;
        zz[mt][j] = mk ? (z - sp) : -1e30f;
        g += x[mt][j];
      }
      gs[mt] = g;
    }
    float hm = 0.f, tot_all = 0.f;
    f32x4 pw[4];
#pragma unroll
    for (int mt = 3; mt >= 0; --mt) {
      float g = gs[mt];
      float v1 = __shfl_down(g, 16), v2 = __shfl_down(g, 32), v3 = __shfl_down(g, 48);
      float hq = (quad < 3 ? v1 : 0.f) + (quad < 2 ? v2 : 0.f) + (quad < 1 ? v3 : 0.f);
      float tot = quad_sum(g);
      float base = R + hm + hq;
      float e3 = 0.f, e2 = x[mt][3], e1 = e2 + x[mt][2], e0 = e1 + x[mt][1];
      pw[mt][0] = __expf(zz[mt][0] + base + e0);
      pw[mt][1] = __expf(zz[mt][1] + base + e1);
      pw[mt][2] = __expf(zz[mt][2] + base + e2);
      pw[mt][3] = __expf(zz[mt][3] + base + e3);
      hm += tot; tot_all += tot;
    }
    R += tot_all;
    pv_mma(ot, sVt, pw, lane);
  }
  const long t = tb + tq;
#pragma unroll
  for (int dt = 0; dt < 4; ++dt) {
    uint2 ov; ov.x = pk2(ot[dt][0], ot[dt][1]); ov.y = pk2(ot[dt][2], ot[dt][3]);
    *(uint2*)(OUT + t * 256 + h * 64 + 16 * dt + 4 * quad) = ov;
  }
}

DI void win_attn_item(const Params& P, int it, u16* sQ, u16* sKunused, u16* sVunused) {
  const int tid = TID(), lane = tid & 63, w = tid >> 6, r16 = lane & 15, quad = lane >> 4;
  const int tbk = 127 - (it >> 3), b = it & 7;
  u16* sK = sQ + 128 * 72;
  u16* sVt = sK + 64 * 72;
  (void)sKunused; (void)sVunused;
  const u16* PROJ = (const u16*)(WSP(P) + WS_PROJ);
  const u16* QR = (const u16*)(WSP(P) + WS_QR);
  u16* OW = (u16*)(WSP(P) + WS_OW);
  const long tb = (long)b * SEQ;
  const int t0 = tbk * 32;
#pragma unroll
  for (int i = 0; i < 4; ++i) {
    const int c = tid + 256 * i, row = c >> 3, ch = c & 7;
    *(uint4*)(sQ + row * 72 + ch * 8) = *(const uint4*)(QR + (tb + t0 + (row & 31)) * 256 + (row >> 5) * 64 + ch * 8);
  }
  __syncthreads();
  bf16x8 bq[2][2];
  int tq[2];
#pragma unroll
  for (int qt = 0; qt < 2; ++qt) {
    const int rowq = 32 * w + 16 * qt + r16;
    bq[qt][0] = *(const bf16x8*)(sQ + rowq * 72 + quad * 8);
    bq[qt][1] = *(const bf16x8*)(sQ + rowq * 72 + 32 + quad * 8);
    tq[qt] = t0 + 16 * qt + r16;
  }
  f32x4 ot[2][4];
#pragma unroll
  for (int qt = 0; qt < 2; ++qt)
#pragma unroll
    for (int dt = 0; dt < 4; ++dt) ot[qt][dt] = (f32x4){0.f, 0.f, 0.f, 0.f};
  float m[2] = {-1e30f, -1e30f}, lsum[2] = {0.f, 0.f};
  const int lo = (t0 - 511) > 0 ? (t0 - 511) : 0;
  const int kb_lo = lo >> 6, kb_hi = (t0 + 31) >> 6;
  uint4 pk0, pk1, pv0, pv1;
  kv_gload(pk0, pk1, pv0, pv1, PROJ + (tb + kb_lo * 64) * PW + P_KV + 256, PROJ + (tb + kb_lo * 64) * PW + P_KV + 320, PW);
  for (int kb = kb_lo; kb <= kb_hi; ++kb) {
    __syncthreads();
    kv_store(pk0, pk1, pv0, pv1, sK, sVt);
    __syncthreads();
    if (kb < kb_hi) kv_gload(pk0, pk1, pv0, pv1, PROJ + (tb + (kb + 1) * 64) * PW + P_KV + 256, PROJ + (tb + (kb + 1) * 64) * PW + P_KV + 320, PW);
#pragma unroll
    for (int qt = 0; qt < 2; ++qt) {
      f32x4 st[4];
      st_mma(st, sK, bq[qt], lane);
      bool msk[4][4];
#pragma unroll
      for (int mt = 0; mt < 4; ++mt)
#pragma unroll
        for (int j = 0; j < 4; ++j) { int s = kb * 64 + 16 * mt + 4 * quad + j; int df = tq[qt] - s; msk[mt][j] = (df >= 0) && (df < 512); }
      softmax_tile(st, msk, m[qt], lsum[qt], ot[qt]);
      pv_mma(ot[qt], sVt, st, lane);
    }
  }
#pragma unroll
  for (int qt = 0; qt < 2; ++qt) {
    const float ls = quad_sum(lsum[qt]);
    const float inv = 1.f / fmaxf(ls, 1e-30f);
    const long t = tb + tq[qt];
#pragma unroll
    for (int dt = 0; dt < 4; ++dt) {
      uint2 ov; ov.x = pk2(ot[qt][dt][0] * inv, ot[qt][dt][1] * inv); ov.y = pk2(ot[qt][dt][2] * inv, ot[qt][dt][3] * inv);
      *(uint2*)(OW + t * 256 + w * 64 + 16 * dt + 4 * quad) = ov;
    }
  }
}

DI void cmp_attn_item(const Params& P, int it, u16* sQ, u16* sK, u16* sVt, float* sImp) {
  const int tid = TID(), lane = tid & 63, w = tid >> 6, r16 = lane & 15, quad = lane >> 4;
  const int tbk = 255 - (it >> 3), b = it & 7;
  const u16* PROJ = (const u16*)(WSP(P) + WS_PROJ);
  const u16* KC = (const u16*)(WSP(P) + WS_KC) + (long)b * 256 * 64;
  const u16* VC = (const u16*)(WSP(P) + WS_VC) + (long)b * 256 * 64;
  u16* OC = (u16*)(WSP(P) + WS_OC);
  u64* SEL = (u64*)(WSP(P) + WS_SEL);
  const long tb = (long)b * SEQ;
  const int t0 = tbk * 16;
  load_q_nsa(sQ, PROJ + (tb + t0) * PW + P_Q, PW);
  for (int e = tid; e < 4 * 16 * 64; e += 256) sImp[e] = 0.f;
  __syncthreads();
  bf16x8 bq[2]; load_qfrag(bq, sQ, w, lane);
  const int tq = t0 + r16;
  const int nv = (tq >= 31) ? ((tq - 31) >> 4) + 1 : 0;
  const int nvmax = (t0 + 15 >= 31) ? ((t0 + 15 - 31) >> 4) + 1 : 0;
  const int ntile = (nvmax + 63) >> 6;
  float m = -1e30f, lsum = 0.f;
  uint4 pk0, pk1, pv0, pv1;
  if (ntile > 0) k_gload(pk0, pk1, KC, 64);
  for (int kt = 0; kt < ntile; ++kt) {
    __syncthreads();
    k_store(pk0, pk1, sK);
    __syncthreads();
    if (kt + 1 < ntile) k_gload(pk0, pk1, KC + (kt + 1) * 64 * 64, 64);
    f32x4 st[4];
    st_mma(st, sK, bq, lane);
    float tm = -1e30f;
#pragma unroll
    for (int mt = 0; mt < 4; ++mt)
#pragma unroll
      for (int j = 0; j < 4; ++j) { int n = kt * 64 + 16 * mt + 4 * quad + j; float s = st[mt][j] * 0.125f; st[mt][j] = s; if (n < nv) tm = fmaxf(tm, s); }
    tm = quad_max(tm);
    float mn = fmaxf(m, tm);
    float ps = 0.f;
#pragma unroll
    for (int mt = 0; mt < 4; ++mt)
#pragma unroll
      for (int j = 0; j < 4; ++j) { int n = kt * 64 + 16 * mt + 4 * quad + j; if (n < nv) ps += __expf(st[mt][j] - mn); }
    lsum = lsum * __expf(m - mn) + ps;
    m = mn;
  }
  lsum = quad_sum(lsum);
  const float inv = (lsum > 0.f) ? 1.f / lsum : 0.f;
  f32x4 ot[4];
#pragma unroll
  for (int dt = 0; dt < 4; ++dt) ot[dt] = (f32x4){0.f, 0.f, 0.f, 0.f};
  float carry = 0.f;
  if (ntile > 0) kv_gload(pk0, pk1, pv0, pv1, KC, VC, 64);
  for (int kt = 0; kt < ntile; ++kt) {
    __syncthreads();
    kv_store(pk0, pk1, pv0, pv1, sK, sVt);
    __syncthreads();
    if (kt + 1 < ntile) kv_gload(pk0, pk1, pv0, pv1, KC + (kt + 1) * 64 * 64, VC + (kt + 1) * 64 * 64, 64);
    f32x4 st[4];
    st_mma(st, sK, bq, lane);
#pragma unroll
    for (int mt = 0; mt < 4; ++mt)
#pragma unroll
      for (int j = 0; j < 4; ++j) { int n = kt * 64 + 16 * mt + 4 * quad + j; st[mt][j] = (n < nv) ? __expf(st[mt][j] * 0.125f - m) * inv : 0.f; }
    pv_mma(ot, sVt, st, lane);
    float prevlast = carry;
#pragma unroll
    for (int mt = 0; mt < 4; ++mt) {
      float pl = st[mt][3];
      float fd = __shfl_up(pl, 16);
      float pprev = (quad > 0) ? fd : prevlast;
      float v = st[mt][0] + st[mt][1] + st[mt][2] + st[mt][3] + pprev;
      sImp[(w * 16 + r16) * 64 + kt * 16 + mt * 4 + quad] = v;
      prevlast = __shfl_down(pl, 48);
    }
    carry = prevlast;
  }
  {
    const long t = tb + tq;
#pragma unroll
    for (int dt = 0; dt < 4; ++dt) {
      uint2 ov; ov.x = pk2(ot[dt][0], ot[dt][1]); ov.y = pk2(ot[dt][2], ot[dt][3]);
      *(uint2*)(OC + t * 256 + w * 64 + 16 * dt + 4 * quad) = ov;
    }
  }
  __syncthreads();
  for (int q = 0; q < 4; ++q) {
    const int tok = 4 * w + q, t = t0 + tok;
    float v = sImp[(0 * 16 + tok) * 64 + lane] + sImp[(1 * 16 + tok) * 64 + lane] + sImp[(2 * 16 + tok) * 64 + lane] + sImp[(3 * 16 + tok) * 64 + lane];
    const int cur = t >> 6;
    if (lane == 0 || lane == cur) v = 1e9f;
    else if (lane * 64 > t) v = -1e30f;
    int cnt = 0;
#pragma unroll
    for (int i2 = 0; i2 < 64; ++i2) {
      float vi = __builtin_bit_cast(float, __builtin_amdgcn_readlane(__builtin_bit_cast(int, v), i2));
      cnt += (vi > v || (vi == v && i2 < lane)) ? 1 : 0;
    }
    u64 mask = __ballot(cnt < 16);
    if (lane == 0) SEL[tb + t] = mask;
  }
}

DI void sel_attn_item(const Params& P, int it, u16* sQ, u16* sKunused, u16* sVunused) {
  const int tid = TID(), lane = tid & 63, w = tid >> 6, r16 = lane & 15, quad = lane >> 4;
  const int tbk = 127 - (it >> 3), b = it & 7;
  u16* sK = sQ + 128 * 72;
  u16* sVt = sK + 64 * 72;
  (void)sKunused; (void)sVunused;
  const u16* PROJ = (const u16*)(WSP(P) + WS_PROJ);
  const u16* QR = (const u16*)(WSP(P) + WS_QR);
  const u16* OC = (const u16*)(WSP(P) + WS_OC);
  const u16* OW = (const u16*)(WSP(P) + WS_OW);
  const u64* SEL = (const u64*)(WSP(P) + WS_SEL);
  u16* OUT = (u16*)(WSP(P) + WS_OM);
  const long tb = (long)b * SEQ;
  const int t0 = tbk * 32;
#pragma unroll
  for (int i = 0; i < 4; ++i) {
    const int c = tid + 256 * i, row = c >> 3, ch = c & 7;
    *(uint4*)(sQ + row * 72 + ch * 8) = *(const uint4*)(QR + (tb + t0 + (row & 31)) * 256 + (row >> 5) * 64 + ch * 8);
  }
  __syncthreads();
  bf16x8 bq[2][2];
  int tq[2]; u64 mysel[2];
#pragma unroll
  for (int qt = 0; qt < 2; ++qt) {
    const int rowq = 32 * w + 16 * qt + r16;
    bq[qt][0] = *(const bf16x8*)(sQ + rowq * 72 + quad * 8);
    bq[qt][1] = *(const bf16x8*)(sQ + rowq * 72 + 32 + quad * 8);
    tq[qt] = t0 + 16 * qt + r16;
    mysel[qt] = SEL[tb + tq[qt]];
  }
  u64 uni = 0;
#pragma unroll
  for (int q = 0; q < 32; ++q) uni |= SEL[tb + t0 + q];
  const int cur = t0 >> 6;
  uni &= (cur == 63) ? ~0ull : ((1ull << (cur + 1)) - 1ull);
  f32x4 ot[2][4];
#pragma unroll
  for (int qt = 0; qt < 2; ++qt)
#pragma unroll
    for (int dt = 0; dt < 4; ++dt) ot[qt][dt] = (f32x4){0.f, 0.f, 0.f, 0.f};
  float m[2] = {-1e30f, -1e30f}, lsum[2] = {0.f, 0.f};
  uint4 pk0, pk1, pv0, pv1;
  int kb = uni ? (__ffsll((long long)uni) - 1) : -1;
  uni &= uni - 1;
  if (kb >= 0) kv_gload(pk0, pk1, pv0, pv1, PROJ + (tb + kb * 64) * PW + P_KV + 128, PROJ + (tb + kb * 64) * PW + P_KV + 192, PW);
  for (int nkb = -1; kb >= 0; kb = nkb) {
    __syncthreads();
    kv_store(pk0, pk1, pv0, pv1, sK, sVt);
    __syncthreads();
    nkb = uni ? (__ffsll((long long)uni) - 1) : -1;
    uni &= uni - 1;
    if (nkb >= 0) kv_gload(pk0, pk1, pv0, pv1, PROJ + (tb + nkb * 64) * PW + P_KV + 128, PROJ + (tb + nkb * 64) * PW + P_KV + 192, PW);
#pragma unroll
    for (int qt = 0; qt < 2; ++qt) {
      f32x4 st[4];
      st_mma(st, sK, bq[qt], lane);
      const bool selq = (mysel[qt] >> kb) & 1ull;
      bool msk[4][4];
#pragma unroll
      for (int mt = 0; mt < 4; ++mt)
#pragma unroll
        for (int j = 0; j < 4; ++j) { int s = kb * 64 + 16 * mt + 4 * quad + j; msk[mt][j] = selq && (s <= tq[qt]); }
      softmax_tile(st, msk, m[qt], lsum[qt], ot[qt]);
      pv_mma(ot[qt], sVt, st, lane);
    }
  }
#pragma unroll
  for (int qt = 0; qt < 2; ++qt) {
    const float ls = quad_sum(lsum[qt]);
    const float inv = 1.f / fmaxf(ls, 1e-30f);
    const long t = tb + tq[qt];
    const float gc = sigmoidf_(bf2f(PROJ[t * PW + P_NG + w * 3 + 0]));
    const float gsl = sigmoidf_(bf2f(PROJ[t * PW + P_NG + w * 3 + 1]));
    const float gw = sigmoidf_(bf2f(PROJ[t * PW + P_NG + w * 3 + 2]));
#pragma unroll
    for (int dt = 0; dt < 4; ++dt) {
      const long o = t * 256 + w * 64 + 16 * dt + 4 * quad;
      uint2 c = *(const uint2*)(OC + o), ww = *(const uint2*)(OW + o);
      float r0 = gc * bf2f((u16)(c.x & 0xffff)) + gsl * ot[qt][dt][0] * inv + gw * bf2f((u16)(ww.x & 0xffff));
      float r1 = gc * bf2f((u16)(c.x >> 16)) + gsl * ot[qt][dt][1] * inv + gw * bf2f((u16)(ww.x >> 16));
      float r2 = gc * bf2f((u16)(c.y & 0xffff)) + gsl * ot[qt][dt][2] * inv + gw * bf2f((u16)(ww.y & 0xffff));
      float r3 = gc * bf2f((u16)(c.y >> 16)) + gsl * ot[qt][dt][3] * inv + gw * bf2f((u16)(ww.y >> 16));
      uint2 ov; ov.x = pk2(r0, r1); ov.y = pk2(r2, r3);
      *(uint2*)(OUT + o) = ov;
    }
  }
}

DI void inproj_tile(const Params& P, int l, int it, u16* sA, u16* sB) {
  const int tid = TID(), lane = tid & 63, w = tid >> 6, r16 = lane & 15, quad = lane >> 4, wm = w >> 1, wn = w & 1;
  int mt, nt; tile_from_q256(it, 22, mt, nt);
  const u16* H = (const u16*)(WSP(P) + WS_H);
  u16* PROJ = (u16*)(WSP(P) + WS_PROJ);
  f32x4 acc[8][4];
  gemm5(acc, H + (long)mt * 256 * DM, DM, (const u16*)(WSP(P) + WS_W + WT_IN) + (long)nt * 128 * DM, DM, DM, sA);
#pragma unroll 1
  for (int h = 0; h < 2; ++h) {
    __syncthreads();
    if (wm == h) {
#pragma unroll
      for (int mi = 0; mi < 8; ++mi)
#pragma unroll
        for (int ni = 0; ni < 4; ++ni)
#pragma unroll
          for (int j = 0; j < 4; ++j) sA[(16 * mi + 4 * quad + j) * 136 + wn * 64 + 16 * ni + r16] = f2bf(acc[mi][ni][j]);
    }
    __syncthreads();
    store_tile_bf16<128>(sA, PROJ + ((long)mt * 256 + h * 128) * PW + nt * 128, PW, 128);
  }
}
DI void glu_tile(const Params& P, int l, int it, u16* sA, u16* sB) {
  const int tid = TID(), lane = tid & 63, w = tid >> 6, r16 = lane & 15, quad = lane >> 4, wm = w >> 1, wn = w & 1;
  const int mt = it >> 2, nt = it & 3;
  const u16* Y5 = (const u16*)(WSP(P) + WS_Y5);
  u16* OUT = (u16*)(WSP(P) + WS_OM) + (long)1 * T_ * 256;
  const u16* Ab = Y5 + (long)mt * 128 * 256;
  const u16* Bb = (const u16*)(WSP(P) + WS_W + WT_GLU) + (long)nt * 128 * 256;
  f32x4 acc[4][4];
  gemm3<4>(acc, g3_ptr(Ab, 256, tid, 0, false), g3_ptr(Ab, 256, tid, 1, false), nullptr, nullptr, 64,
           g3_ptr(Bb, 256, tid, 0, false), g3_ptr(Bb, 256, tid, 1, false), nullptr, nullptr, 256, sA, 16L * 256, 16L * 256);
  __syncthreads();
#pragma unroll
  for (int mi = 0; mi < 4; ++mi)
#pragma unroll
    for (int ni = 0; ni < 2; ++ni)
#pragma unroll
      for (int j = 0; j < 4; ++j)
        sA[(wm * 64 + 16 * mi + 4 * quad + j) * 72 + wn * 32 + 16 * ni + r16] = f2bf(acc[mi][ni][j] * sigmoidf_(acc[mi][ni + 2][j]));
  __syncthreads();
  store_tile_bf16<64>(sA, OUT + (long)mt * 128 * 256 + nt * 64, 256, 128);
}
DI void merge_tile(const Params& P, int l, int it, u16* sA, u16* sB) {
  const int tid = TID(), lane = tid & 63, w = tid >> 6, r16 = lane & 15, quad = lane >> 4, wm = w >> 1, wn = w & 1;
  int mt, nt; tile_from_q(it, 8, mt, nt);
  const u16* H = (const u16*)(WSP(P) + WS_H);
  const u16* OM = (const u16*)(WSP(P) + WS_OM);
  u16* MERGED = (u16*)(WSP(P) + WS_MERGED);
  uint2 outp[4][4];
#pragma unroll
  for (int mi = 0; mi < 4; ++mi)
#pragma unroll
    for (int ni = 0; ni < 4; ++ni) outp[mi][ni] = make_uint2(0u, 0u);
#pragma unroll 1
  for (int m = 0; m < 4; ++m) {
    uint2 gp[4][4];
    {
      f32x4 ag[4][4];
      const u16* Ab = H + (long)mt * 128 * DM;
      const u16* Bb = (const u16*)(WSP(P) + WS_W + WT_G) + ((long)(m * 1024 + nt * 128)) * DM;
      gemm3<4, true>(ag, g3_ptr(Ab, DM, tid, 0, false), g3_ptr(Ab, DM, tid, 1, false), nullptr, nullptr, 64,
               g3_ptr(Bb, DM, tid, 0, false), g3_ptr(Bb, DM, tid, 1, false), nullptr, nullptr, DM, sA, 16L * DM, 16L * DM);
#pragma unroll
      for (int mi = 0; mi < 4; ++mi)
#pragma unroll
        for (int ni = 0; ni < 4; ++ni) {
          gp[mi][ni].x = pk2(sigmoidf_(ag[mi][ni][0]), sigmoidf_(ag[mi][ni][1]));
          gp[mi][ni].y = pk2(sigmoidf_(ag[mi][ni][2]), sigmoidf_(ag[mi][ni][3]));
        }
    }
    {
      f32x4 av[4][4];
      const u16* Ab = OM + ((long)m * T_ + (long)mt * 128) * 256;
      const u16* Bb = (const u16*)(WSP(P) + WS_W + WT_BR) + ((long)(m * 1024 + nt * 128)) * 256;
      gemm3<4, true>(av, g3_ptr(Ab, 256, tid, 0, false), g3_ptr(Ab, 256, tid, 1, false), nullptr, nullptr, 64,
               g3_ptr(Bb, 256, tid, 0, false), g3_ptr(Bb, 256, tid, 1, false), nullptr, nullptr, 256, sA, 16L * 256, 16L * 256);
#pragma unroll
      for (int mi = 0; mi < 4; ++mi)
#pragma unroll
        for (int ni = 0; ni < 4; ++ni) {
          const float o0 = bf2f((u16)(outp[mi][ni].x & 0xffff)) + av[mi][ni][0] * bf2f((u16)(gp[mi][ni].x & 0xffff));
          const float o1 = bf2f((u16)(outp[mi][ni].x >> 16)) + av[mi][ni][1] * bf2f((u16)(gp[mi][ni].x >> 16));
          const float o2 = bf2f((u16)(outp[mi][ni].y & 0xffff)) + av[mi][ni][2] * bf2f((u16)(gp[mi][ni].y & 0xffff));
          const float o3 = bf2f((u16)(outp[mi][ni].y >> 16)) + av[mi][ni][3] * bf2f((u16)(gp[mi][ni].y >> 16));
          outp[mi][ni].x = pk2(o0, o1); outp[mi][ni].y = pk2(o2, o3);
        }
    }
  }
  __syncthreads();
#pragma unroll
  for (int mi = 0; mi < 4; ++mi)
#pragma unroll
    for (int ni = 0; ni < 4; ++ni)
#pragma unroll
      for (int j = 0; j < 4; ++j) {
        const unsigned wv = (j < 2) ? outp[mi][ni].x : outp[mi][ni].y;
        sA[(wm * 64 + 16 * mi + 4 * quad + j) * 136 + wn * 64 + 16 * ni + r16] = (u16)((j & 1) ? (wv >> 16) : (wv & 0xffff));
      }
  __syncthreads();
  store_tile_bf16<128>(sA, MERGED + (long)mt * 128 * DM + nt * 128, DM, 128);
}
DI void resid_tile(const u16* A, int K, const u16* Bt, const float* resid, float* out, int it, u16* sA, u16* sB) {
  const int tid = TID(), lane = tid & 63, w = tid >> 6, r16 = lane & 15, quad = lane >> 4, wm = w >> 1, wn = w & 1;
  int mt, nt; tile_from_q256(it, 8, mt, nt);
  f32x4 acc[8][4];
  gemm5(acc, A + (long)mt * 256 * K, K, Bt + (long)nt * 128 * K, K, K, sA);
  float* sC = (float*)sA + w * (32 * 68);
#pragma unroll
  for (int hp = 0; hp < 4; ++hp) {
    __syncthreads();
#pragma unroll
    for (int mi2 = 0; mi2 < 2; ++mi2)
#pragma unroll
      for (int ni = 0; ni < 4; ++ni)
#pragma unroll
        for (int j = 0; j < 4; ++j) sC[(16 * mi2 + 4 * quad + j) * 68 + 16 * ni + r16] = acc[2 * hp + mi2][ni][j];
    __syncthreads();
#pragma unroll
    for (int q = 0; q < 8; ++q) {
      const int c = lane + 64 * q, row = c >> 4, c4 = (c & 15) * 4;
      const long o = ((long)mt * 256 + wm * 128 + 32 * hp + row) * DM + nt * 128 + wn * 64 + c4;
      const float4 rv = *(const float4*)(resid + o);
      const f32x4 cv = *(const f32x4*)(sC + row * 68 + c4);
      *(float4*)(out + o) = make_float4(rv.x + cv[0], rv.y + cv[1], rv.z + cv[2], rv.w + cv[3]);
    }
  }
}
DI void ffn1_tile(const Params& P, int l, int it, u16* sA, u16* sB) {
  const int tid = TID(), lane = tid & 63, w = tid >> 6, r16 = lane & 15, quad = lane >> 4, wm = w >> 1, wn = w & 1;
  int mt, nt; tile_from_q256(it, 44, mt, nt);
  const u16* H = (const u16*)(WSP(P) + WS_H);
  u16* ACT = (u16*)(WSP(P) + WS_PROJ);
  f32x4 acc[8][4];
  gemm5(acc, H + (long)mt * 256 * DM, DM, (const u16*)(WSP(P) + WS_W + WT_GU) + (long)nt * 128 * DM, DM, DM, sA);
#pragma unroll 1
  for (int h = 0; h < 2; ++h) {
    __syncthreads();
    if (wm == h) {
#pragma unroll
      for (int mi = 0; mi < 8; ++mi)
#pragma unroll
        for (int ni = 0; ni < 2; ++ni)
#pragma unroll
          for (int j = 0; j < 4; ++j)
            sA[(16 * mi + 4 * quad + j) * 72 + wn * 32 + 16 * ni + r16] = f2bf(siluf_(acc[mi][ni][j]) * acc[mi][ni + 2][j]);
    }
    __syncthreads();
    store_tile_bf16<64>(sA, ACT + ((long)mt * 256 + h * 128) * DFF + nt * 64, DFF, 128);
  }
}

__global__ void __launch_bounds__(256, LB2) fwd_megakernel(Params P) {
  cg::grid_group grid = cg::this_grid();
  __shared__ __attribute__((aligned(16))) float lds[17920];
  __shared__ int s_item;
  unsigned* cnt = (unsigned*)(WSP(P) + WS_CNT);
  const int xcd = (int)(__builtin_amdgcn_s_getreg((3 << 11) | 20) & 0xF) & 7;
  __shared__ int s_rank;
  if (threadIdx.x == 0) s_rank = (int)atomicAdd(cnt + 900 + xcd, 1u);
  __syncthreads();
  const int xrank = __builtin_amdgcn_readfirstlane(s_rank);
  u16* sA = (u16*)lds;
  u16* sB = sA + 128 * 80;
  u16* aQ = (u16*)lds;
  u16* aK = aQ + 64 * 72;
  u16* aV = aK + 64 * 72;
  float* aImp = (float*)(aV + 64 * 72);
  for (int ph = P.ph_lo; ph < P.ph_hi; ++ph) {
    const int l = ph / 11, sp = ph % 11;
    const float* xin = (l == 0) ? PIN(P, 0) : P.out;
    const int nrep = (PROBE_DUP != 0 && l == 0 && ((PROBE_DUP >> sp) & 1)) ? 2 : 1;
    for (int rep = 0; rep < nrep; ++rep) {
    unsigned* pc = cnt + (ph + 32 * rep) * 8;
    switch (sp) {
      case 0: if (PHASE_MASK & (1 << 0)) {
        phase_rmsnorm(xin, PIN(P, 2) + l * DM, (u16*)(WSP(P) + WS_H));
        phase_convert(P, l, lds);
        if (l == 0) phase_rope_table((const int*)PIN(P, 1), (float*)(WSP(P) + WS_COS), (float*)(WSP(P) + WS_SIN));
      } break;
      case 1: if (PHASE_MASK & (1 << 1)) {
        XCD_STATIC_LOOP(16 * 22, inproj_tile(P, l, it, sA, sB))
      } break;
      case 2: if (PHASE_MASK & (1 << 2)) {
        for (;;) {
          int it = next_item(pc, &s_item); if (it >= 64 + 3 * 2048) break;
          if (it < 64) cmp1_tile(P, l, it, sA, sB);
          else if (it < 64 + 2048) gdn_p1_item(P, l, it - 64, lds);
          else if (it < 64 + 4096) s5_pass1_item(P, l, it - 64 - 2048, lds);
          else nsa_prep_item(P, l, it - 64 - 4096);
        }
      } break;
      case 3: if (PHASE_MASK & (1 << 3)) {
        for (;;) {
          int it = next_item(pc, &s_item); if (it >= 128 + 3072 + 64) break;
          if (it < 128) gdn_p2_item(P, it, lds);
          else if (it < 128 + 2048) sb_attn_item(P, it - 128, aQ, aK, aV);
          else if (it < 128 + 3072) win_attn_item(P, it - 128 - 2048, aQ, aK, aV);
          else if (it < 128 + 3072 + 32) s5_carry_item(P, l, it - 128 - 3072);
          else cmp2_tile(P, l, it - 128 - 3072 - 32, sA, sB, lds + 17000);
        }
      } break;
      case 4: if (PHASE_MASK & (1 << 4)) {
        for (;;) {
          int it = next_item(pc, &s_item); if (it >= 3 * 2048) break;
          if (it < 2048) cmp_attn_item(P, it, aQ, aK, aV, aImp);
          else if (it < 4096) s5_pass2_item(P, l, it - 2048, lds);
          else gdn_post_item(P, l, it - 4096);
        }
      } break;
      case 5: if (PHASE_MASK & (1 << 5)) {
        for (;;) {
          int it = next_item(pc, &s_item); if (it >= 1024 + 1024) break;
          if (it < 1024) sel_attn_item(P, it, aQ, aK, aV);
          else glu_tile(P, l, it - 1024, sA, sB);
        }
      } break;
      case 6: if (PHASE_MASK & (1 << 6)) {
        XCD_STATIC_LOOP(32 * 8, merge_tile(P, l, it, sA, sB))
      } break;
      case 7: if (PHASE_MASK & (1 << 7)) {
        XCD_STATIC_LOOP(16 * 8, resid_tile((const u16*)(WSP(P) + WS_MERGED), DM, (const u16*)(WSP(P) + WS_W + WT_OUT), xin, P.out, it, sA, sB))
      } break;
      case 8: if (PHASE_MASK & (1 << 8)) {
        phase_rmsnorm(P.out, PIN(P, 26) + l * DM, (u16*)(WSP(P) + WS_H));
      } break;
      case 9: if (PHASE_MASK & (1 << 9)) {
        XCD_STATIC_LOOP(16 * 44, ffn1_tile(P, l, it, sA, sB))
      } break;
      case 10: if (PHASE_MASK & (1 << 10)) {
        XCD_STATIC_LOOP(16 * 8, resid_tile((const u16*)(WSP(P) + WS_PROJ), DFF, (const u16*)(WSP(P) + WS_W + WT_D), P.out, P.out, it, sA, sB))
      } break;
    }
    if (rep + 1 < nrep) grid.sync();
    }
    if (ph + 1 < P.ph_hi) grid.sync();
  }
}

extern "C" void kernel_launch(void* const* d_in, const int* in_sizes, int n_in, void* d_out, int out_size, void* d_ws, size_t ws_size,
                              hipStream_t stream) {
  static int grid_blocks = 0;
  if (!grid_blocks) {
    int dev = 0, cus = 0, per_cu = 0;
    hipGetDevice(&dev);
    hipDeviceGetAttribute(&cus, hipDeviceAttributeMultiprocessorCount, dev);
    hipOccupancyMaxActiveBlocksPerMultiprocessor(&per_cu, fwd_megakernel, 256, 0);
    if (per_cu < 1) per_cu = 1;
    if (per_cu > 2) per_cu = 2;
    grid_blocks = cus * per_cu;
    if (ws_size < WS_W + WT_END) fprintf(stderr, "kernel_launch: workspace too small: %zu\n", ws_size);
  }
  hipMemsetAsync((char*)d_ws + WS_CNT, 0, 4096, stream);
  Params p{};
  for (int i = 0; i < 30; ++i) p.in[i] = (const float*)d_in[i];
  p.out = (float*)d_out;
  p.ws = (unsigned char*)d_ws;
  p.ph_lo = 0; p.ph_hi = NPHASE;
  void* args[] = {&p};
  hipError_t e = hipLaunchCooperativeKernel((void*)fwd_megakernel, dim3(grid_blocks), dim3(256), args, 0, stream);
  if (e != hipSuccess) fprintf(stderr, "cooperative launch failed: %s (grid %d)\n", hipGetErrorString(e), grid_blocks);
}
```

Baseline: 6.086 ms.

## Switch big GEMMs from 256x128 gemm5 tiles to interleaved 128x128 gemm3 pipeline

```diff
diff --git a/kernel.hip b/kernel.hip
--- a/kernel.hip
+++ b/kernel.hip
@@ -50,7 +50,6 @@
 
 DI int TID() { int t = threadIdx.x; asm volatile("" : "+v"(t)); return t; }
 DI unsigned char* WSP(const Params& P) { size_t z = 0; asm volatile("" : "+s"(z)); return P.ws + z; }
-DI const float* PIN(const Params& P, int i) { asm volatile("" : "+s"(i)); return P.in[i]; }
 DI u16 f2bf(float x) { unsigned u = __float_as_uint(x); u += 0x7fffu + ((u >> 16) & 1u); return (u16)(u >> 16); }
 DI float bf2f(u16 h) { return __uint_as_float(((unsigned)h) << 16); }
 DI unsigned pk2(float a, float b) { return (unsigned)f2bf(a) | ((unsigned)f2bf(b) << 16); }
@@ -210,6 +209,37 @@
   const int nk = K >> 6;
   __syncthreads();
   G3_ISSUE(0)
+  if (!LEAN && BN == 128) {
+#define G3_PIECE(I, KT) { const unsigned st_ = lds0 + (((KT) & 1) ? STAGE * 2 : 0); const long ka_ = (long)(KT) * a_kstep, kb_ = (long)(KT) * 64; \
+      const unsigned la_ = __builtin_amdgcn_readfirstlane(st_ + wu * 4096u); \
+      if ((I) == 0) G3_GLDS(ap0 + ka_, la_); else if ((I) == 1) G3_GLDS(ap1 + ka_, la_ + 1024u); \
+      else if ((I) == 2) G3_GLDS((a16 ? ap0 + a16 : ap2) + ka_, la_ + 2048u); else if ((I) == 3) G3_GLDS((a16 ? ap1 + a16 : ap3) + ka_, la_ + 3072u); \
+      else if ((I) == 4) G3_GLDS(bp0 + kb_, la_ + 16384u); else if ((I) == 5) G3_GLDS(bp1 + kb_, la_ + 17408u); \
+      else if ((I) == 6) G3_GLDS((b16 ? bp0 + b16 : bp2) + kb_, la_ + 18432u); else G3_GLDS((b16 ? bp1 + b16 : bp3) + kb_, la_ + 19456u); }
+#define G3_STEP(KT, DOISSUE) { const u16* sAs = sbase + ((KT) & 1) * STAGE; const u16* sBs = sAs + 8192; \
+      _Pragma("unroll") for (int ks = 0; ks < 2; ++ks) { \
+        const int pcol = ((ks * 4 + quad) ^ sz) * 8; \
+        bf16x8 af[4], bg[NTW]; \
+        _Pragma("unroll") for (int mi = 0; mi < 4; ++mi) af[mi] = *(const bf16x8*)(sAs + (wm * 64 + 16 * mi + r16) * 64 + pcol); \
+        _Pragma("unroll") for (int ni = 0; ni < NTW; ++ni) bg[ni] = *(const bf16x8*)(sBs + (wn * (BN / 2) + 16 * ni + r16) * 64 + pcol); \
+        _Pragma("unroll") for (int mi = 0; mi < 4; ++mi) { \
+          _Pragma("unroll") for (int ni = 0; ni < NTW; ++ni) acc[mi][ni] = __builtin_amdgcn_mfma_f32_16x16x32_bf16(af[mi], bg[ni], acc[mi][ni], 0, 0, 0); \
+          if (DOISSUE) G3_PIECE(ks * 4 + mi, (KT) + 1) \
+          __builtin_amdgcn_sched_barrier(0); } } }
+#pragma unroll 1
+    for (int kt = 0; kt < nk - 1; ++kt) {
+      asm volatile("s_waitcnt vmcnt(0) lgkmcnt(0)" ::: "memory");
+      __builtin_amdgcn_s_barrier();
+      asm volatile("" ::: "memory");
+      G3_STEP(kt, true)
+    }
+    asm volatile("s_waitcnt vmcnt(0) lgkmcnt(0)" ::: "memory");
+    __builtin_amdgcn_s_barrier();
+    asm volatile("" ::: "memory");
+    G3_STEP(nk - 1, false)
+#undef G3_PIECE
+#undef G3_STEP
+  } else
 #pragma unroll 1
   for (int kt = 0; kt < nk; ++kt) {
     asm volatile("s_waitcnt vmcnt(0) lgkmcnt(0)" ::: "memory");
@@ -248,54 +278,6 @@
 #undef G3_ISSUE
 #undef G3_GLDS
 }
-DI int g5_sw(int row) { const int q = (row >> 2) & 3; return (q == 0) ? 0 : (q == 1) ? 2 : (q == 2) ? 3 : 1; }
-DI void gemm5(f32x4 (&acc)[8][4], const u16* Abase, long lda, const u16* Bbase, long ldb, int K, u16* sbase) {
-  const int tid = TID(), lane = tid & 63, w = tid >> 6, r16 = lane & 15, quad = lane >> 4;
-  const int wm = w >> 1, wn = w & 1;
-  const int lrow = lane >> 2, pcs = ((lane & 3) ^ g5_sw(lrow)) * 8;
-  const u16* ap = Abase + (long)(64 * w + lrow) * lda + pcs;
-  const u16* bp = Bbase + (long)(32 * w + lrow) * ldb + pcs;
-  const long a16 = 16 * lda, b16 = 16 * ldb;
-  const int pcol = (quad ^ g5_sw(r16)) * 8;
-  const unsigned lds0 = (unsigned)(size_t)sbase;
-  const unsigned la0 = __builtin_amdgcn_readfirstlane(lds0 + (unsigned)w * 4096u);
-  const unsigned lb0 = __builtin_amdgcn_readfirstlane(lds0 + 16384u + (unsigned)w * 2048u);
-#define G5_GLDS(GP, LOFF) asm volatile("s_mov_b32 m0, %1\n\ts_nop 0\n\tglobal_load_lds_dwordx4 %0, off" :: "v"(GP), "s"(LOFF) : "memory", "m0")
-#define G5_ISSUE(KT) { const unsigned so_ = ((KT) & 1) ? 24576u : 0u; const long ko_ = (long)(KT) * 32; \
-    G5_GLDS(ap + ko_, la0 + so_); G5_GLDS(ap + (ko_ + a16), la0 + so_ + 1024u); G5_GLDS(ap + (ko_ + 2 * a16), la0 + so_ + 2048u); G5_GLDS(ap + (ko_ + 3 * a16), la0 + so_ + 3072u); \
-    G5_GLDS(bp + ko_, lb0 + so_); G5_GLDS(bp + (ko_ + b16), lb0 + so_ + 1024u); }
-#pragma unroll
-  for (int mi = 0; mi < 8; ++mi)
-#pragma unroll
-    for (int ni = 0; ni < 4; ++ni) acc[mi][ni] = (f32x4){0.f, 0.f, 0.f, 0.f};
-  const int nk = K >> 5;
-  __syncthreads();
-  G5_ISSUE(0)
-#pragma unroll 1
-  for (int kt = 0; kt < nk; ++kt) {
-    asm volatile("s_waitcnt vmcnt(0) lgkmcnt(0)" ::: "memory");
-    __builtin_amdgcn_s_barrier();
-    asm volatile("" ::: "memory");
-    if (kt + 1 < nk) G5_ISSUE(kt + 1)
-    const u16* sAs = sbase + (kt & 1) * 12288;
-    const u16* sBs = sAs + 8192;
-    bf16x8 bg[4];
-#pragma unroll
-    for (int ni = 0; ni < 4; ++ni) bg[ni] = *(const bf16x8*)(sBs + (wn * 64 + 16 * ni + r16) * 32 + pcol);
-#pragma unroll
-    for (int mi = 0; mi < 8; ++mi) {
-      const bf16x8 af = *(const bf16x8*)(sAs + (wm * 128 + 16 * mi + r16) * 32 + pcol);
-#pragma unroll
-      for (int ni = 0; ni < 4; ++ni) acc[mi][ni] = __builtin_amdgcn_mfma_f32_16x16x32_bf16(af, bg[ni], acc[mi][ni], 0, 0, 0);
-    }
-  }
-#undef G5_GLDS
-#undef G5_ISSUE
-}
-DI void tile_from_q256(int it, int numN, int& mt, int& nt) {
-  const int per = 16 * numN, q = it / per, i = it % per, g = i / (4 * numN), rem = i % (4 * numN);
-  nt = rem >> 2; mt = 16 * q + 4 * g + (rem & 3);
-}
 template <int NCOLS>
 DI void store_tile_bf16(const u16* sC, u16* gdst, long ld, int rows_valid) {
   constexpr int CPR = NCOLS / 8, LS = NCOLS + 8;
@@ -314,23 +296,23 @@
 DI const float* conv_colptr(const Params& P, int l, int mat, int np, long& ld) {
   int which;
   switch (mat) {
-    case 0: ld = DIN; return PIN(P, 3) + (long)l * DM * DIN + proj_src_col(np);
-    case 1: ld = DIN; return PIN(P, 3) + (long)l * DM * DIN + 2708 + np;
-    case 2: ld = DM; return PIN(P, 24) + ((long)(l * 4 + (np >> 10)) * 256) * DM + (np & 1023);
-    case 3: ld = DM; return PIN(P, 25) + (long)l * DM * DM + np;
-    case 4: { int o = pair_col(np, which); ld = DFF; return (which ? PIN(P, 28) : PIN(P, 27)) + (long)l * DM * DFF + o; }
-    case 5: ld = DM; return PIN(P, 29) + (long)l * DFF * DM + np;
-    case 6: { int o = pair_col(np, which); ld = 512; return PIN(P, 19) + (long)l * 256 * 512 + which * 256 + o; }
-    case 7: ld = 256; return PIN(P, (np >> 8) ? 9 : 7) + (long)l * 2048 * 256 + (np & 255);
-    default: ld = 64; return PIN(P, (np >> 6) ? 10 : 8) + (long)l * 256 * 64 + (np & 63);
+    case 0: ld = DIN; return P.in[3] + (long)l * DM * DIN + proj_src_col(np);
+    case 1: ld = DIN; return P.in[3] + (long)l * DM * DIN + 2708 + np;
+    case 2: ld = DM; return P.in[24] + ((long)(l * 4 + (np >> 10)) * 256) * DM + (np & 1023);
+    case 3: ld = DM; return P.in[25] + (long)l * DM * DM + np;
+    case 4: { int o = pair_col(np, which); ld = DFF; return (which ? P.in[28] : P.in[27]) + (long)l * DM * DFF + o; }
+    case 5: ld = DM; return P.in[29] + (long)l * DFF * DM + np;
+    case 6: { int o = pair_col(np, which); ld = 512; return P.in[19] + (long)l * 256 * 512 + which * 256 + o; }
+    case 7: ld = 256; return P.in[(np >> 8) ? 9 : 7] + (long)l * 2048 * 256 + (np & 255);
+    default: ld = 64; return P.in[(np >> 6) ? 10 : 8] + (long)l * 256 * 64 + (np & 63);
   }
 }
 DI void phase_convert(const Params& P, int l, float* lds) {
   const int tid = TID();
   if (blockIdx.x < 64) {
     const int kv = blockIdx.x >> 5, ks = blockIdx.x & 31;
-    const float* pos = PIN(P, 6) + (long)(l * 2 + kv) * 2048 + ks * 64;
-    const float* w1 = PIN(P, kv ? 9 : 7) + (long)l * 2048 * 256 + (long)ks * 64 * 256 + tid;
+    const float* pos = P.in[6] + (long)(l * 2 + kv) * 2048 + ks * 64;
+    const float* w1 = P.in[kv ? 9 : 7] + (long)l * 2048 * 256 + (long)ks * 64 * 256 + tid;
     float a = 0.f;
 #pragma unroll 8
     for (int k = 0; k < 64; ++k) a += pos[k] * w1[(long)k * 256];
@@ -492,16 +474,16 @@
 
 struct S5Coef { float ar, ai; float bbr[16], bbi[16]; };
 DI void s5_coef(const Params& P, int l, int g, int p, S5Coef& C) {
-  float dt = expf(PIN(P, 13)[l * 16 + g]);
-  float lr = PIN(P, 11)[(l * 16 + g) * 64 + p], li = PIN(P, 12)[(l * 16 + g) * 64 + p];
+  float dt = expf(P.in[13][l * 16 + g]);
+  float lr = P.in[11][(l * 16 + g) * 64 + p], li = P.in[12][(l * 16 + g) * 64 + p];
   float mag = expf(lr * dt);
   double s, c; sincos_d((double)(li * dt), s, c);
   C.ar = mag * (float)c; C.ai = mag * (float)s;
   float den = lr * lr + li * li;
   float fr = ((C.ar - 1.f) * lr + C.ai * li) / den;
   float fi = (C.ai * lr - (C.ar - 1.f) * li) / den;
-  const float* br = PIN(P, 14) + ((long)(l * 16 + g) * 64 + p) * 16;
-  const float* bi = PIN(P, 15) + ((long)(l * 16 + g) * 64 + p) * 16;
+  const float* br = P.in[14] + ((long)(l * 16 + g) * 64 + p) * 16;
+  const float* bi = P.in[15] + ((long)(l * 16 + g) * 64 + p) * 16;
 #pragma unroll
   for (int c2 = 0; c2 < 16; ++c2) {
     float b_r = br[c2], b_i = bi[c2];
@@ -551,8 +533,8 @@
 DI void s5_carry_item(const Params& P, int l, int it) {
   const int idx = it * 256 + TID();
   const int b = idx >> 10, gp = idx & 1023, g = gp >> 6, p = gp & 63;
-  float dt = expf(PIN(P, 13)[l * 16 + g]);
-  float lr = PIN(P, 11)[(l * 16 + g) * 64 + p], li = PIN(P, 12)[(l * 16 + g) * 64 + p];
+  float dt = expf(P.in[13][l * 16 + g]);
+  float lr = P.in[11][(l * 16 + g) * 64 + p], li = P.in[12][(l * 16 + g) * 64 + p];
   float mag = expf(lr * dt * 64.f);
   double s, c; sincos_d((double)(li * dt) * 64.0, s, c);
   float ar = mag * (float)c, ai = mag * (float)s;
@@ -581,13 +563,13 @@
   bf16x8 bfr[4];
 #pragma unroll
   for (int ks = 0; ks < 4; ++ks) {
-    const float* src = PIN(P, (ks < 2) ? 16 : 17) + ((long)(l * 16 + g) * 16 + r16) * 64 + (ks & 1) * 32 + quad * 8;
+    const float* src = P.in[(ks < 2) ? 16 : 17] + ((long)(l * 16 + g) * 16 + r16) * 64 + (ks & 1) * 32 + quad * 8;
     const float4 v0 = ((const float4*)src)[0], v1 = ((const float4*)src)[1];
     const float sg = (ks < 2) ? 1.f : -1.f;
     uint4 pu; pu.x = pk2(sg * v0.x, sg * v0.y); pu.y = pk2(sg * v0.z, sg * v0.w); pu.z = pk2(sg * v1.x, sg * v1.y); pu.w = pk2(sg * v1.z, sg * v1.w);
     bfr[ks] = __builtin_bit_cast(bf16x8, pu);
   }
-  const float dsk = PIN(P, 18)[l * 256 + g * 16 + r16];
+  const float dsk = P.in[18][l * 256 + g * 16 + r16];
   s5_load_u(su, PROJ, b, chunk, g, lane);
   __syncthreads();
   const float2 c0 = ((const float2*)(WSP(P) + WS_CARRY))[((long)(b * 64 + chunk) * 16 + g) * 64 + lane];
@@ -644,7 +626,7 @@
 #pragma unroll
     for (int g = 0; g < 6; ++g) {
       const int col = (g < 4) ? (P_Q + g * 64) : (g == 4 ? P_KV + 128 : P_KV + 256);
-      const float wg = (g < 4) ? PIN(P, 4)[l * 64 + lane] : PIN(P, 5)[(l * 3 + (g - 3)) * 64 + lane];
+      const float wg = (g < 4) ? P.in[4][l * 64 + lane] : P.in[5][(l * 3 + (g - 3)) * 64 + lane];
       u16* ptr = PROJ + t * PW + col + lane;
       float v = bf2f(*ptr);
       float ss = wave_sum(v * v);
@@ -731,7 +713,7 @@
         for (int ni = 0; ni < 2; ++ni) {
           int col = wn * 32 + 16 * ni + r16;
           float v = acc[mi][ni][j] * sc;
-          if (kv == 0) v *= PIN(P, 5)[(l * 3 + 0) * 64 + col];
+          if (kv == 0) v *= P.in[5][(l * 3 + 0) * 64 + col];
           OUT[((long)(b * 256 + n)) * 64 + col] = f2bf(v);
         }
       }
@@ -751,7 +733,7 @@
   float* sg = sBeta + 64;
   u16* sQb = (u16*)(sg + 64);
   u16* sKb = sQb + 64 * 72;
-  const float* cw = PIN(P, 20) + (long)l * 4 * 768;
+  const float* cw = P.in[20] + (long)l * 4 * 768;
   if (tid < 192) {
     const int cp = tid % 96, th = tid / 96;
     const int c0 = 2 * cp, which = c0 >> 6, d = c0 & 63, C = which * 256 + h * 64 + d;
@@ -793,7 +775,7 @@
     const float bl = bf2f(PROJ[t * PW + P_GB + h]);
     const float al = bf2f(PROJ[t * PW + P_GA + h]);
     sBeta[row] = sigmoidf_(bl);
-    sg[row] = -expf(PIN(P, 21)[l * 4 + h]) * softplusf_(al + PIN(P, 22)[l * 4 + h]);
+    sg[row] = -expf(P.in[21][l * 4 + h]) * softplusf_(al + P.in[22][l * 4 + h]);
   }
   __syncthreads();
   if (tid < 64) {
@@ -1012,7 +994,7 @@
   const int lane = TID() & 63, w = TID() >> 6;
   const u16* PROJ = (const u16*)(WSP(P) + WS_PROJ);
   u16* O = (u16*)(WSP(P) + WS_OM) + (long)2 * T_ * 256;
-  const float wn = PIN(P, 23)[l * 64 + lane];
+  const float wn = P.in[23][l * 64 + lane];
 #pragma unroll 4
   for (int q = 0; q < 16; ++q) {
     long t = (long)it * 16 + w * 4 + (q >> 2); int h = q & 3;
@@ -1366,25 +1348,23 @@
 
 DI void inproj_tile(const Params& P, int l, int it, u16* sA, u16* sB) {
   const int tid = TID(), lane = tid & 63, w = tid >> 6, r16 = lane & 15, quad = lane >> 4, wm = w >> 1, wn = w & 1;
-  int mt, nt; tile_from_q256(it, 22, mt, nt);
+  int mt, nt; tile_from_q(it, 22, mt, nt);
   const u16* H = (const u16*)(WSP(P) + WS_H);
   u16* PROJ = (u16*)(WSP(P) + WS_PROJ);
-  f32x4 acc[8][4];
-  gemm5(acc, H + (long)mt * 256 * DM, DM, (const u16*)(WSP(P) + WS_W + WT_IN) + (long)nt * 128 * DM, DM, DM, sA);
-#pragma unroll 1
-  for (int h = 0; h < 2; ++h) {
-    __syncthreads();
-    if (wm == h) {
-#pragma unroll
-      for (int mi = 0; mi < 8; ++mi)
-#pragma unroll
-        for (int ni = 0; ni < 4; ++ni)
-#pragma unroll
-          for (int j = 0; j < 4; ++j) sA[(16 * mi + 4 * quad + j) * 136 + wn * 64 + 16 * ni + r16] = f2bf(acc[mi][ni][j]);
-    }
-    __syncthreads();
-    store_tile_bf16<128>(sA, PROJ + ((long)mt * 256 + h * 128) * PW + nt * 128, PW, 128);
-  }
+  const u16* Ab = H + (long)mt * 128 * DM;
+  const u16* Bb = (const u16*)(WSP(P) + WS_W + WT_IN) + (long)nt * 128 * DM;
+  f32x4 acc[4][4];
+  gemm3<4>(acc, g3_ptr(Ab, DM, tid, 0, false), g3_ptr(Ab, DM, tid, 1, false), nullptr, nullptr, 64,
+           g3_ptr(Bb, DM, tid, 0, false), g3_ptr(Bb, DM, tid, 1, false), nullptr, nullptr, DM, sA, 16L * DM, 16L * DM);
+  __syncthreads();
+#pragma unroll
+  for (int mi = 0; mi < 4; ++mi)
+#pragma unroll
+    for (int ni = 0; ni < 4; ++ni)
+#pragma unroll
+      for (int j = 0; j < 4; ++j) sA[(wm * 64 + 16 * mi + 4 * quad + j) * 136 + wn * 64 + 16 * ni + r16] = f2bf(acc[mi][ni][j]);
+  __syncthreads();
+  store_tile_bf16<128>(sA, PROJ + (long)mt * 128 * PW + nt * 128, PW, 128);
 }
 DI void glu_tile(const Params& P, int l, int it, u16* sA, u16* sB) {
   const int tid = TID(), lane = tid & 63, w = tid >> 6, r16 = lane & 15, quad = lane >> 4, wm = w >> 1, wn = w & 1;
@@ -1468,12 +1448,15 @@
 }
 DI void resid_tile(const u16* A, int K, const u16* Bt, const float* resid, float* out, int it, u16* sA, u16* sB) {
   const int tid = TID(), lane = tid & 63, w = tid >> 6, r16 = lane & 15, quad = lane >> 4, wm = w >> 1, wn = w & 1;
-  int mt, nt; tile_from_q256(it, 8, mt, nt);
-  f32x4 acc[8][4];
-  gemm5(acc, A + (long)mt * 256 * K, K, Bt + (long)nt * 128 * K, K, K, sA);
+  int mt, nt; tile_from_q(it, 8, mt, nt);
+  const u16* Ab = A + (long)mt * 128 * K;
+  const u16* Bb = Bt + (long)nt * 128 * K;
+  f32x4 acc[4][4];
+  gemm3<4>(acc, g3_ptr(Ab, K, tid, 0, false), g3_ptr(Ab, K, tid, 1, false), nullptr, nullptr, 64,
+           g3_ptr(Bb, K, tid, 0, false), g3_ptr(Bb, K, tid, 1, false), nullptr, nullptr, K, sA, 16L * K, 16L * K);
   float* sC = (float*)sA + w * (32 * 68);
 #pragma unroll
-  for (int hp = 0; hp < 4; ++hp) {
+  for (int hp = 0; hp < 2; ++hp) {
     __syncthreads();
 #pragma unroll
     for (int mi2 = 0; mi2 < 2; ++mi2)
@@ -1485,7 +1468,7 @@
 #pragma unroll
     for (int q = 0; q < 8; ++q) {
       const int c = lane + 64 * q, row = c >> 4, c4 = (c & 15) * 4;
-      const long o = ((long)mt * 256 + wm * 128 + 32 * hp + row) * DM + nt * 128 + wn * 64 + c4;
+      const long o = ((long)mt * 128 + wm * 64 + 32 * hp + row) * DM + nt * 128 + wn * 64 + c4;
       const float4 rv = *(const float4*)(resid + o);
       const f32x4 cv = *(const f32x4*)(sC + row * 68 + c4);
       *(float4*)(out + o) = make_float4(rv.x + cv[0], rv.y + cv[1], rv.z + cv[2], rv.w + cv[3]);
@@ -1494,26 +1477,24 @@
 }
 DI void ffn1_tile(const Params& P, int l, int it, u16* sA, u16* sB) {
   const int tid = TID(), lane = tid & 63, w = tid >> 6, r16 = lane & 15, quad = lane >> 4, wm = w >> 1, wn = w & 1;
-  int mt, nt; tile_from_q256(it, 44, mt, nt);
+  int mt, nt; tile_from_q(it, 44, mt, nt);
   const u16* H = (const u16*)(WSP(P) + WS_H);
   u16* ACT = (u16*)(WSP(P) + WS_PROJ);
-  f32x4 acc[8][4];
-  gemm5(acc, H + (long)mt * 256 * DM, DM, (const u16*)(WSP(P) + WS_W + WT_GU) + (long)nt * 128 * DM, DM, DM, sA);
-#pragma unroll 1
-  for (int h = 0; h < 2; ++h) {
-    __syncthreads();
-    if (wm == h) {
-#pragma unroll
-      for (int mi = 0; mi < 8; ++mi)
-#pragma unroll
-        for (int ni = 0; ni < 2; ++ni)
-#pragma unroll
-          for (int j = 0; j < 4; ++j)
-            sA[(16 * mi + 4 * quad + j) * 72 + wn * 32 + 16 * ni + r16] = f2bf(siluf_(acc[mi][ni][j]) * acc[mi][ni + 2][j]);
-    }
-    __syncthreads();
-    store_tile_bf16<64>(sA, ACT + ((long)mt * 256 + h * 128) * DFF + nt * 64, DFF, 128);
-  }
+  const u16* Ab = H + (long)mt * 128 * DM;
+  const u16* Bb = (const u16*)(WSP(P) + WS_W + WT_GU) + (long)nt * 128 * DM;
+  f32x4 acc[4][4];
+  gemm3<4>(acc, g3_ptr(Ab, DM, tid, 0, false), g3_ptr(Ab, DM, tid, 1, false), nullptr, nullptr, 64,
+           g3_ptr(Bb, DM, tid, 0, false), g3_ptr(Bb, DM, tid, 1, false), nullptr, nullptr, DM, sA, 16L * DM, 16L * DM);
+  __syncthreads();
+#pragma unroll
+  for (int mi = 0; mi < 4; ++mi)
+#pragma unroll
+    for (int ni = 0; ni < 2; ++ni)
+#pragma unroll
+      for (int j = 0; j < 4; ++j)
+        sA[(wm * 64 + 16 * mi + 4 * quad + j) * 72 + wn * 32 + 16 * ni + r16] = f2bf(siluf_(acc[mi][ni][j]) * acc[mi][ni + 2][j]);
+  __syncthreads();
+  store_tile_bf16<64>(sA, ACT + (long)mt * 128 * DFF + nt * 64, DFF, 128);
 }
 
 __global__ void __launch_bounds__(256, LB2) fwd_megakernel(Params P) {
@@ -1525,7 +1506,7 @@
   __shared__ int s_rank;
   if (threadIdx.x == 0) s_rank = (int)atomicAdd(cnt + 900 + xcd, 1u);
   __syncthreads();
-  const int xrank = __builtin_amdgcn_readfirstlane(s_rank);
+  const int xrank = s_rank;
   u16* sA = (u16*)lds;
   u16* sB = sA + 128 * 80;
   u16* aQ = (u16*)lds;
@@ -1534,18 +1515,18 @@
   float* aImp = (float*)(aV + 64 * 72);
   for (int ph = P.ph_lo; ph < P.ph_hi; ++ph) {
     const int l = ph / 11, sp = ph % 11;
-    const float* xin = (l == 0) ? PIN(P, 0) : P.out;
+    const float* xin = (l == 0) ? P.in[0] : P.out;
     const int nrep = (PROBE_DUP != 0 && l == 0 && ((PROBE_DUP >> sp) & 1)) ? 2 : 1;
     for (int rep = 0; rep < nrep; ++rep) {
     unsigned* pc = cnt + (ph + 32 * rep) * 8;
     switch (sp) {
       case 0: if (PHASE_MASK & (1 << 0)) {
-        phase_rmsnorm(xin, PIN(P, 2) + l * DM, (u16*)(WSP(P) + WS_H));
+        phase_rmsnorm(xin, P.in[2] + l * DM, (u16*)(WSP(P) + WS_H));
         phase_convert(P, l, lds);
-        if (l == 0) phase_rope_table((const int*)PIN(P, 1), (float*)(WSP(P) + WS_COS), (float*)(WSP(P) + WS_SIN));
+        if (l == 0) phase_rope_table((const int*)P.in[1], (float*)(WSP(P) + WS_COS), (float*)(WSP(P) + WS_SIN));
       } break;
       case 1: if (PHASE_MASK & (1 << 1)) {
-        XCD_STATIC_LOOP(16 * 22, inproj_tile(P, l, it, sA, sB))
+        XCD_STATIC_LOOP(32 * 22, inproj_tile(P, l, it, sA, sB))
       } break;
       case 2: if (PHASE_MASK & (1 << 2)) {
         for (;;) {
@@ -1585,16 +1566,16 @@
         XCD_STATIC_LOOP(32 * 8, merge_tile(P, l, it, sA, sB))
       } break;
       case 7: if (PHASE_MASK & (1 << 7)) {
-        XCD_STATIC_LOOP(16 * 8, resid_tile((const u16*)(WSP(P) + WS_MERGED), DM, (const u16*)(WSP(P) + WS_W + WT_OUT), xin, P.out, it, sA, sB))
+        XCD_STATIC_LOOP(32 * 8, resid_tile((const u16*)(WSP(P) + WS_MERGED), DM, (const u16*)(WSP(P) + WS_W + WT_OUT), xin, P.out, it, sA, sB))
       } break;
       case 8: if (PHASE_MASK & (1 << 8)) {
-        phase_rmsnorm(P.out, PIN(P, 26) + l * DM, (u16*)(WSP(P) + WS_H));
+        phase_rmsnorm(P.out, P.in[26] + l * DM, (u16*)(WSP(P) + WS_H));
       } break;
       case 9: if (PHASE_MASK & (1 << 9)) {
-        XCD_STATIC_LOOP(16 * 44, ffn1_tile(P, l, it, sA, sB))
+        XCD_STATIC_LOOP(32 * 44, ffn1_tile(P, l, it, sA, sB))
       } break;
       case 10: if (PHASE_MASK & (1 << 10)) {
-        XCD_STATIC_LOOP(16 * 8, resid_tile((const u16*)(WSP(P) + WS_PROJ), DFF, (const u16*)(WSP(P) + WS_W + WT_D), P.out, P.out, it, sA, sB))
+        XCD_STATIC_LOOP(32 * 8, resid_tile((const u16*)(WSP(P) + WS_PROJ), DFF, (const u16*)(WSP(P) + WS_W + WT_D), P.out, P.out, it, sA, sB))
       } break;
     }
     if (rep + 1 < nrep) grid.sync();
```

New measurement: 6.041 ms. About the same (-0.7%).
